# Kernel tuning notes

Measured on AMD Instinct MI355X. Metric: run time of the kernel, lower is better.

## Reference

```python
import math
import jax
import jax.numpy as jnp
from jax import lax

D_MODEL = 1024
BATCH = 8
SEQ = 2048
DEPTH = 2

HEAD_DIM = 64
GRID_W = 64
N_MEM = 256
A_HEADS = 8
A_WIDTH = A_HEADS * HEAD_DIM
A_GROUPS = ((128, 1), (512, 4), (2048, 16))
BAND_BLOCK = 64
B_HEADS = 8
B_WIDTH = B_HEADS * HEAD_DIM
B_DECAY_LORA = 64
B_ICLR_LORA = 64
B_GN_EPS = 64e-5
B_MIX_COLS = 3 * B_WIDTH + 2 * B_DECAY_LORA + 2 * B_ICLR_LORA
C_HEADS = 8
C_KV_HEADS = 2
C_REP = C_HEADS // C_KV_HEADS
C_WIDTH = C_HEADS * HEAD_DIM
C_KV_WIDTH = C_KV_HEADS * HEAD_DIM
ROPE_THETA = 10000.0
D_HEADS = 4
D_VDIM = 2 * HEAD_DIM
D_QK_WIDTH = D_HEADS * 2 * HEAD_DIM
D_V_WIDTH = D_HEADS * D_VDIM
M_HEADS = 4
M_WIDTH = M_HEADS * HEAD_DIM
NUM_BUCKETS = 32
REL_MAX_DISTANCE = 1024
QBLK = 128
N_BRANCHES = 5

A_SPLIT = (A_WIDTH, A_WIDTH, A_WIDTH, A_WIDTH)
B_SPLIT = (B_WIDTH, B_WIDTH, B_WIDTH, 2 * B_DECAY_LORA, 2 * B_ICLR_LORA, B_WIDTH)
C_SPLIT = (C_WIDTH, C_KV_WIDTH, C_KV_WIDTH, C_WIDTH)
D_SPLIT = (D_QK_WIDTH, D_QK_WIDTH, D_V_WIDTH, D_V_WIDTH)
M_SPLIT = (M_WIDTH, M_WIDTH)
BRANCH_WIDTHS = (A_WIDTH, B_WIDTH, C_WIDTH, D_V_WIDTH, M_WIDTH)

F32 = jnp.float32
NEG_INF = -1e30


def split_last(t, sizes):
    parts, start = [], 0
    for size in sizes:
        parts.append(t[..., start:start + size])
        start += size
    return parts


def to_heads(t, n_heads):
    b, s, _ = t.shape
    return t.reshape(b, s, n_heads, -1).transpose(0, 2, 1, 3)


def from_heads(t):
    b, h, s, d = t.shape
    return t.transpose(0, 2, 1, 3).reshape(b, s, h * d)


def layer_norm(t, g, b, eps=1e-5):
    tf = t.astype(F32)
    mu = jnp.mean(tf, -1, keepdims=True)
    var = jnp.mean(jnp.square(tf - mu), -1, keepdims=True)
    return ((tf - mu) * lax.rsqrt(var + eps) * g + b).astype(t.dtype)


def rms_norm(t, g, eps=1e-6):
    tf = t.astype(F32)
    return (tf * lax.rsqrt(jnp.mean(jnp.square(tf), -1, keepdims=True) + eps) * g).astype(t.dtype)


def rel_bucket(rel):
    nb = NUM_BUCKETS // 2
    max_exact = nb // 2
    n = jnp.abs(rel)
    nf = jnp.maximum(n, 1).astype(F32)
    large = max_exact + (jnp.log(nf / max_exact) / math.log(REL_MAX_DISTANCE / max_exact)
                         * (nb - max_exact)).astype(jnp.int32)
    large = jnp.minimum(large, nb - 1)
    return jnp.where(rel > 0, nb, 0) + jnp.where(n < max_exact, n, large)


def dilated_branch(q, k, v, table, window, dil):
    b, h, s, d = q.shape
    radius = window // (2 * dil)
    L = s // dil
    nblk = -(-L // BAND_BLOCK)
    lp = nblk * BAND_BLOCK
    kw = BAND_BLOCK + 2 * radius

    def strided(t):
        return t.reshape(b, h, L, dil, d).swapaxes(2, 3)

    qs = jnp.pad(strided(q), ((0, 0), (0, 0), (0, 0), (0, lp - L), (0, 0)))
    kpad = ((0, 0), (0, 0), (0, 0), (radius, radius + lp - L), (0, 0))
    ks = jnp.pad(strided(k), kpad)
    vs = jnp.pad(strided(v), kpad)
    qb = qs.reshape(b, h, dil, nblk, BAND_BLOCK, d)
    idx = (jnp.arange(nblk) * BAND_BLOCK)[:, None] + jnp.arange(kw)[None, :]
    kb = ks[:, :, :, idx]
    vb = vs[:, :, :, idx]
    off = jnp.arange(kw)[None, :] - radius - jnp.arange(BAND_BLOCK)[:, None]
    bias = jnp.moveaxis(table[rel_bucket(off * dil)], -1, 0).astype(F32)
    kpos = idx - radius
    valid = (jnp.abs(off) <= radius)[None] & ((kpos >= 0) & (kpos < L))[:, None, :]
    logits = jnp.einsum('bhrnqd,bhrnkd->bhrnqk', qb, kb).astype(F32) * (d ** -0.5) + bias[:, None, None]
    logits = jnp.where(valid, logits, NEG_INF)
    m = jnp.max(logits, -1, keepdims=True)
    e = jnp.exp(logits - m)
    den = jnp.sum(e, -1, keepdims=True)
    o = jnp.einsum('bhrnqk,bhrnkd->bhrnqd', e, vb.astype(F32)) / den
    lse = (m + jnp.log(den))[..., 0]
    o = o.reshape(b, h, dil, lp, d)[:, :, :, :L].swapaxes(2, 3).reshape(b, h, s, d)
    lse = lse.reshape(b, h, dil, lp)[..., :L].swapaxes(2, 3).reshape(b, h, s)
    return o, lse


def mixer_dilated(pa, table_a):
    q, k, v, g = split_last(pa, A_SPLIT)
    q, k, v = (to_heads(t, A_HEADS) for t in (q, k, v))
    outs, lses = [], []
    for window, dil in A_GROUPS:
        o, lse = dilated_branch(q, k, v, table_a, window, dil)
        outs.append(o)
        lses.append(lse)
    wts = jax.nn.softmax(jnp.stack(lses), axis=0)
    o = jnp.sum(wts[..., None] * jnp.stack(outs), axis=0)
    return from_heads(o).astype(pa.dtype) * jax.nn.silu(g)


def rwkv7_step(state, inp):
    r, w, k, v, a, bb = inp
    sa = jnp.einsum('bhij,bhj->bhi', state, a)
    state = state * w[:, :, None, :] + sa[..., None] * bb[:, :, None, :] + v[..., None] * k[:, :, None, :]
    return state, jnp.einsum('bhij,bhj->bhi', state, r)


def mixer_rwkv(pb, mu, w0, w_up, a0, a_up, k_k, k_a, r_k, ln_g, ln_b):
    b, s, _ = pb.shape
    xm, g = pb[..., :B_MIX_COLS], pb[..., B_MIX_COLS:]
    prev = jnp.pad(xm[:, :-1], ((0, 0), (1, 0), (0, 0)))
    nxt = jnp.pad(xm[:, 1:], ((0, 0), (0, 1), (0, 0)))
    xm = xm + mu[0] * (prev - xm) + mu[1] * (nxt - xm)
    r, k, v, wd, ad = (t.astype(F32) for t in split_last(xm, B_SPLIT[:5]))
    wd = wd.reshape(b, s, 2, B_DECAY_LORA)
    ad = ad.reshape(b, s, 2, B_ICLR_LORA)
    w_log = -jax.nn.softplus(-(w0 + jnp.einsum('bser,erc->bsec', jnp.tanh(wd), w_up))) - 0.5
    decay = jnp.exp(-jnp.exp(w_log.astype(F32)))
    a = jax.nn.sigmoid((a0 + jnp.einsum('bser,erc->bsec', ad, a_up)).astype(F32))
    kk = (k * k_k).reshape(b, s, B_HEADS, HEAD_DIM)
    kk = (kk / jnp.maximum(jnp.linalg.norm(kk, axis=-1, keepdims=True), 1e-12)).reshape(b, s, B_WIDTH)

    def seq_heads(t):
        return t.reshape(b, s, B_HEADS, HEAD_DIM).transpose(1, 0, 2, 3)

    rh, vh, ah = seq_heads(r), seq_heads(v), seq_heads(-kk)
    ys, bonuses = [], []
    for e, rev in ((0, False), (1, True)):
        ke = k * (1.0 + (a[:, :, e] - 1.0) * k_a)
        be = kk * a[:, :, e]
        xs = (rh, seq_heads(decay[:, :, e]), seq_heads(ke), vh, ah, seq_heads(be))
        _, ye = lax.scan(rwkv7_step, jnp.zeros((b, B_HEADS, HEAD_DIM, HEAD_DIM), F32), xs, reverse=rev)
        ys.append(ye)
        bonuses.append(jnp.sum((r * ke * r_k.reshape(-1)).reshape(b, s, B_HEADS, HEAD_DIM), -1, keepdims=True))
    y = (ys[0] + ys[1]).transpose(1, 0, 2, 3)
    mu_y = jnp.mean(y, -1, keepdims=True)
    var_y = jnp.mean(jnp.square(y - mu_y), -1, keepdims=True)
    gn = ((y - mu_y) * lax.rsqrt(var_y + B_GN_EPS)).reshape(b, s, B_WIDTH) * ln_g + ln_b
    bonus = ((bonuses[0] + bonuses[1]) * v.reshape(b, s, B_HEADS, HEAD_DIM)).reshape(b, s, B_WIDTH)
    return (gn + bonus).astype(pb.dtype) * jax.nn.silu(g)


def axial_rope(t, row, col):
    d = t.shape[-1]
    half = d // 2
    qtr = half // 2
    freqs = ROPE_THETA ** (-(jnp.arange(qtr, dtype=F32) / qtr))

    def rot(u, pos):
        ang = pos.astype(F32)[:, None] * freqs[None, :]
        c, sn = jnp.cos(ang), jnp.sin(ang)
        u1, u2 = u[..., :qtr], u[..., qtr:]
        return jnp.concatenate([u1 * c - u2 * sn, u1 * sn + u2 * c], -1)

    tf = t.astype(F32)
    return jnp.concatenate([rot(tf[..., :half], row), rot(tf[..., half:], col)], -1).astype(t.dtype)


def mixer_axial_gqa(pc, qn_g, kn_g, row, col):
    b, s, _ = pc.shape
    q, k, v, g = split_last(pc, C_SPLIT)
    q = axial_rope(rms_norm(q.reshape(b, s, C_HEADS, HEAD_DIM), qn_g).transpose(0, 2, 1, 3), row, col)
    k = axial_rope(rms_norm(k.reshape(b, s, C_KV_HEADS, HEAD_DIM), kn_g).transpose(0, 2, 1, 3), row, col)
    v = to_heads(v, C_KV_HEADS)
    q = q.reshape(b, C_KV_HEADS, C_REP, s, HEAD_DIM)
    scale = HEAD_DIM ** -0.5

    def block(i):
        qb = lax.dynamic_slice_in_dim(q, i * QBLK, QBLK, axis=3)
        p = jax.nn.softmax(jnp.einsum('bgrqd,bgkd->bgrqk', qb, k).astype(F32) * scale, axis=-1)
        return jnp.einsum('bgrqk,bgkd->bgrqd', p, v.astype(F32))

    o = lax.map(block, jnp.arange(s // QBLK))
    o = jnp.moveaxis(o, 0, 3).reshape(b, C_HEADS, s, HEAD_DIM)
    return from_heads(o).astype(pc.dtype) * jax.nn.silu(g)


def mixer_diff(pd, lam_params, subln_g, table_d, layer_idx):
    b, s, _ = pd.shape
    q, k, v, g = split_last(pd, D_SPLIT)
    q = q.reshape(b, s, D_HEADS, 2, HEAD_DIM).transpose(3, 0, 2, 1, 4)
    k = k.reshape(b, s, D_HEADS, 2, HEAD_DIM).transpose(3, 0, 2, 1, 4)
    v = to_heads(v, D_HEADS).astype(F32)
    lam_init = 0.8 - 0.6 * math.exp(-0.3 * layer_idx)
    lq1, lk1, lq2, lk2 = lam_params[0], lam_params[1], lam_params[2], lam_params[3]
    lam = (jnp.exp(jnp.sum(lq1 * lk1)) - jnp.exp(jnp.sum(lq2 * lk2)) + lam_init).astype(F32)
    scale = HEAD_DIM ** -0.5
    kpos = jnp.arange(s)

    def block(i):
        start = i * QBLK
        qb = lax.dynamic_slice_in_dim(q, start, QBLK, axis=3)
        rel = kpos[None, :] - (start + jnp.arange(QBLK))[:, None]
        bias = jnp.moveaxis(table_d[rel_bucket(rel)], -1, 0).astype(F32)
        p = jax.nn.softmax(jnp.einsum('cbhqd,cbhkd->cbhqk', qb, k).astype(F32) * scale + bias, axis=-1)
        return jnp.einsum('bhqk,bhkd->bhqd', p[0] - lam * p[1], v)

    o = lax.map(block, jnp.arange(s // QBLK))
    o = jnp.moveaxis(o, 0, 2).reshape(b, D_HEADS, s, D_VDIM)
    o = rms_norm(o, subln_g, eps=1e-5) * (1.0 - lam_init)
    return from_heads(o).astype(pd.dtype) * jax.nn.silu(g)


def mixer_memory(pm, mem, w_mem_kv):
    q, g = split_last(pm, M_SPLIT)
    q = to_heads(q, M_HEADS)
    km, vm = split_last(jnp.einsum('bmd,dc->bmc', mem, w_mem_kv), (M_WIDTH, M_WIDTH))
    km, vm = to_heads(km, M_HEADS), to_heads(vm, M_HEADS)
    p = jax.nn.softmax(jnp.einsum('bhqd,bhmd->bhqm', q, km).astype(F32) * (HEAD_DIM ** -0.5), axis=-1)
    o = jnp.einsum('bhqm,bhmd->bhqd', p, vm.astype(F32))
    return from_heads(o).astype(pm.dtype) * jax.nn.silu(g)


def gated_merge(h, branch_outs, w_branch, w_gate, b_gate):
    d = h.shape[-1]
    terms, start = [], 0
    for i, (o, wdt) in enumerate(zip(branch_outs, BRANCH_WIDTHS)):
        proj = jnp.einsum('bsc,cd->bsd', o, w_branch[start:start + wdt])
        gate = jax.nn.sigmoid(jnp.einsum('bsd,de->bse', h, w_gate[:, i * d:(i + 1) * d]) + b_gate[i * d:(i + 1) * d])
        terms.append(gate * proj)
        start += wdt
    return sum(terms[1:], terms[0])


def setup_inputs(seed: int = 0) -> dict:
    key = jax.random.key(seed)
    ks = jax.random.split(key, 28)
    d = D_MODEL
    in_cols = sum(A_SPLIT) + sum(B_SPLIT) + sum(C_SPLIT) + sum(D_SPLIT) + sum(M_SPLIT)
    beta = (8 * DEPTH) ** -0.25

    def nrm(k, shape, scale):
        return scale * jax.random.normal(k, shape, F32)

    w_branch = jnp.concatenate(
        [nrm(jax.random.fold_in(ks[21], i), (DEPTH, wdt, d), beta * wdt ** -0.5)
         for i, wdt in enumerate(BRANCH_WIDTHS)], axis=1)
    return {
        'x': nrm(ks[0], (BATCH, SEQ, d), 1.0),
        'mem': nrm(ks[1], (BATCH, N_MEM, d), 1.0),
        'ln_in_g': 1.0 + nrm(ks[2], (d,), 0.02),
        'ln_in_b': nrm(ks[3], (d,), 0.02),
        'rel_bias': nrm(ks[4], (NUM_BUCKETS, A_HEADS + D_HEADS), 0.5),
        'w_in': nrm(ks[5], (DEPTH, d, in_cols), d ** -0.5),
        'shift_mu': jax.random.uniform(ks[6], (DEPTH, 2, B_MIX_COLS), F32, 0.0, 0.5),
        'rwkv_w0': jax.random.uniform(ks[7], (DEPTH, 2, B_WIDTH), F32, -6.5, -1.0),
        'rwkv_w_up': nrm(ks[8], (DEPTH, 2, B_DECAY_LORA, B_WIDTH), 0.1),
        'rwkv_a0': nrm(ks[9], (DEPTH, 2, B_WIDTH), 0.1),
        'rwkv_a_up': nrm(ks[10], (DEPTH, 2, B_ICLR_LORA, B_WIDTH), 0.5 * B_ICLR_LORA ** -0.5),
        'rwkv_k_k': 0.85 + nrm(ks[11], (DEPTH, B_WIDTH), 0.05),
        'rwkv_k_a': 1.0 + nrm(ks[12], (DEPTH, B_WIDTH), 0.05),
        'rwkv_r_k': nrm(ks[13], (DEPTH, B_HEADS, HEAD_DIM), 0.1),
        'rwkv_ln_g': 1.0 + nrm(ks[14], (DEPTH, B_WIDTH), 0.02),
        'rwkv_ln_b': nrm(ks[15], (DEPTH, B_WIDTH), 0.02),
        'c_qnorm_g': 1.0 + nrm(ks[16], (DEPTH, HEAD_DIM), 0.02),
        'c_knorm_g': 1.0 + nrm(ks[17], (DEPTH, HEAD_DIM), 0.02),
        'd_lambda': nrm(ks[18], (DEPTH, 4, HEAD_DIM), 0.1),
        'd_subln_g': 1.0 + nrm(ks[19], (DEPTH, D_VDIM), 0.02),
        'w_mem_kv': nrm(ks[20], (DEPTH, d, 2 * M_WIDTH), d ** -0.5),
        'w_branch': w_branch,
        'w_gate': nrm(ks[22], (DEPTH, d, N_BRANCHES * d), d ** -0.5),
        'b_gate': nrm(ks[23], (DEPTH, N_BRANCHES * d), 0.1),
        'w_out': nrm(ks[24], (DEPTH, d, d), beta * d ** -0.5),
        'ln_g': 1.0 + nrm(ks[25], (DEPTH, d), 0.02),
        'ln_b': nrm(ks[26], (DEPTH, d), 0.02),
    }


def reference(x, mem, ln_in_g, ln_in_b, rel_bias, w_in, shift_mu, rwkv_w0, rwkv_w_up, rwkv_a0,
              rwkv_a_up, rwkv_k_k, rwkv_k_a, rwkv_r_k, rwkv_ln_g, rwkv_ln_b, c_qnorm_g, c_knorm_g,
              d_lambda, d_subln_g, w_mem_kv, w_branch, w_gate, b_gate, w_out, ln_g, ln_b):
    s = x.shape[1]
    rows = s // GRID_W
    row = jnp.repeat(jnp.arange(rows, dtype=jnp.int32), GRID_W)
    col = jnp.tile(jnp.arange(GRID_W, dtype=jnp.int32), rows)
    table_a = rel_bias[:, :A_HEADS]
    table_d = rel_bias[:, A_HEADS:]
    alpha = (2 * DEPTH) ** 0.25
    mixer_sizes = (sum(A_SPLIT), sum(B_SPLIT), sum(C_SPLIT), sum(D_SPLIT), sum(M_SPLIT))
    h = layer_norm(x, ln_in_g, ln_in_b)
    for l in range(DEPTH):
        p = jnp.einsum('bsd,dc->bsc', h, w_in[l])
        pa, pb, pc, pd, pm = split_last(p, mixer_sizes)
        o_a = mixer_dilated(pa, table_a)
        o_b = mixer_rwkv(pb, shift_mu[l], rwkv_w0[l], rwkv_w_up[l], rwkv_a0[l], rwkv_a_up[l],
                         rwkv_k_k[l], rwkv_k_a[l], rwkv_r_k[l], rwkv_ln_g[l], rwkv_ln_b[l])
        o_c = mixer_axial_gqa(pc, c_qnorm_g[l], c_knorm_g[l], row, col)
        o_d = mixer_diff(pd, d_lambda[l], d_subln_g[l], table_d, l)
        o_m = mixer_memory(pm, mem, w_mem_kv[l])
        y = gated_merge(h, (o_a, o_b, o_c, o_d, o_m), w_branch[l], w_gate[l], b_gate[l])
        out = jnp.einsum('bsd,de->bse', y, w_out[l])
        h = layer_norm(alpha * h + out, ln_g[l], ln_b[l])
    return h
```

## Files before the change

### kernel.hip

```cpp
#include <hip/hip_runtime.h>
#include <hip/hip_cooperative_groups.h>
#include <stdint.h>
#include <stdio.h>
namespace cg = cooperative_groups;

#ifndef MEGA
#define MEGA 1
#endif
#ifndef DUP_PHASE
#define DUP_PHASE 0
#endif

#define DEVI __device__ __forceinline__
typedef unsigned short bf16_t;
typedef short bf16x8 __attribute__((ext_vector_type(8)));
typedef float f32x4 __attribute__((ext_vector_type(4)));
typedef float f32x2 __attribute__((ext_vector_type(2)));
typedef unsigned u32x4 __attribute__((ext_vector_type(4)));
typedef unsigned u32x2 __attribute__((ext_vector_type(2)));
typedef __bf16 bf16x2_t __attribute__((ext_vector_type(2)));

constexpr int S = 2048, DM = 1024, NBATCH = 8, T_ALL = NBATCH * S;
constexpr int NB = 4, TC = NB * S, NCHUNK = NBATCH / NB;
constexpr int PC = 8192;
constexpr int A_Q = 0, A_K = 512, A_V = 1024, A_G = 1536;
constexpr int B_R = 2048, B_K = 2560, B_V = 3072, B_WD = 3584, B_AD = 3712, B_G = 3840;
constexpr int C_Q = 4352, C_K = 4864, C_V = 4992, C_G = 5120;
constexpr int D_Q = 5632, D_K = 6144, D_V = 6656, D_G = 7168;
constexpr int M_Q = 7680, M_G = 7936;
constexpr int NMEM = 256;
constexpr float LOG2E = 1.4426950408889634f;
constexpr float NEGBIG = -1e30f;
constexpr int LDS_CTRL = 73728;
constexpr int LDS_BYTES_C = LDS_CTRL + 64;

constexpr size_t MiB = 1u << 20;
constexpr size_t WS_CTL = 0;
constexpr size_t WS_TAB = 1 * MiB;
constexpr size_t WS_WIN = 2 * MiB;
constexpr size_t WS_WGATE = 18 * MiB;
constexpr size_t WS_WBR = 28 * MiB;
constexpr size_t WS_WOUT = 32 * MiB + 512 * 1024;
constexpr size_t WS_WMEM = 36 * MiB + 512 * 1024;
constexpr size_t WS_MEMB = 38 * MiB + 512 * 1024;
constexpr size_t WS_MEMKV = 42 * MiB + 512 * 1024;
constexpr size_t WS_HB = 46 * MiB + 512 * 1024;
constexpr size_t WS_P = 78 * MiB + 512 * 1024;
constexpr size_t WS_AT = 206 * MiB + 512 * 1024;
constexpr size_t WS_LSE = 230 * MiB + 512 * 1024;
constexpr size_t WS_YS = 231 * MiB + 256 * 1024;
constexpr size_t WS_BON = 247 * MiB + 256 * 1024;
constexpr size_t WS_STATS = 248 * MiB;
constexpr size_t WS_BONP = 250 * MiB;
constexpr size_t WS_END = 252 * MiB;
constexpr int TB_COS = 0, TB_SIN = 1024, TB_BD = 2048  , TB_BA = 2048 + 16384  , TB_LAM = 2048 + 16384 + 6144  , TB_BA2 = 24640  ;

struct Params {
  const float* in[27];
  float* out;
  unsigned char* ws;
};

#define LAUNDER_S(x) asm volatile("" : "+s"(x))
#define GAS __attribute__((address_space(1)))
#define LAUNDER_GP(x) do { size_t o_ = 0; asm volatile("" : "+s"(o_)); x += o_; } while (0)
#define LAUNDER_V(x) asm volatile("" : "+v"(x))
DEVI unsigned pk2(float lo, float hi) { f32x2 v = {lo, hi}; return __builtin_bit_cast(unsigned, __builtin_convertvector(v, bf16x2_t)); }
DEVI float bflo(unsigned u) { return __uint_as_float(u << 16); }
DEVI float bfhi(unsigned u) { return __uint_as_float(u & 0xffff0000u); }
DEVI float bf1(bf16_t b) { return __uint_as_float(((unsigned)b) << 16); }
DEVI float rcp_f(float x) { return __builtin_amdgcn_rcpf(x); }
DEVI float silu_f(float x) { return x * rcp_f(1.f + __expf(-x)); }
DEVI float sigmoid_f(float x) { return rcp_f(1.f + __expf(-x)); }
DEVI float wave_sum(float v) {
#pragma unroll
  for (int o = 1; o < 64; o <<= 1) v += __shfl_xor(v, o);
  return v;
}
DEVI float row16_sum(float v) {
  v += __int_as_float(__builtin_amdgcn_update_dpp(0, __float_as_int(v), 0x128, 0xf, 0xf, false));
  v += __int_as_float(__builtin_amdgcn_update_dpp(0, __float_as_int(v), 0x124, 0xf, 0xf, false));
  v += __int_as_float(__builtin_amdgcn_update_dpp(0, __float_as_int(v), 0x122, 0xf, 0xf, false));
  v += __int_as_float(__builtin_amdgcn_update_dpp(0, __float_as_int(v), 0x121, 0xf, 0xf, false));
  return v;
}
#define ATTN_WAIT_BARRIER(N) do { asm volatile("s_waitcnt vmcnt(" #N ")" ::: "memory"); asm volatile("s_waitcnt lgkmcnt(0)" ::: "memory"); __builtin_amdgcn_s_barrier(); } while (0)
DEVI f32x4 mfma16(bf16x8 a, bf16x8 b, f32x4 c) { return __builtin_amdgcn_mfma_f32_16x16x32_bf16(a, b, c, 0, 0, 0); }

DEVI int rel_bucket(int rel) {
  int n = rel < 0 ? -rel : rel;
  int b;
  if (n < 8) b = n; else if (n < 15) b = 8; else if (n < 27) b = 9; else if (n < 50) b = 10; else if (n < 91) b = 11;
  else if (n < 166) b = 12; else if (n < 305) b = 13; else if (n < 559) b = 14; else b = 15;
  return (rel > 0 ? 16 : 0) + b;
}

DEVI void tconv_tile(const float* __restrict__ src, int K, int N, bf16_t* __restrict__ dst, int ldd, int tile, float* lds) {
  int tid = threadIdx.x; LAUNDER_V(tid);
  const int ntn = N >> 6, tk = tile / ntn, tn = tile - tk * ntn, k0 = tk * 64, n0 = tn * 64;
  {
    const int cx = tid & 63, ry = tid >> 6;
#pragma unroll
    for (int i = 0; i < 16; ++i) { const int k = 4 * i + ry; lds[k * 65 + cx] = src[(size_t)(k0 + k) * N + n0 + cx]; }
  }
  __syncthreads();
  {
    const int kx = tid & 7, ny = tid >> 3;
#pragma unroll
    for (int i = 0; i < 2; ++i) {
      const int n = ny + 32 * i; const float* s = lds + (8 * kx) * 65 + n;
      u32x4 o; o.x = pk2(s[0], s[65]); o.y = pk2(s[130], s[195]); o.z = pk2(s[260], s[325]); o.w = pk2(s[390], s[455]);
      *(u32x4*)(dst + (size_t)(n0 + n) * ldd + k0 + 8 * kx) = o;
    }
  }
  __syncthreads();
}

DEVI void convert_layer_weights(const Params& p, int l, int first, int stride, float* lds, int last = 16 * 128 + 16 * 80 + 36 * 16 + 16 * 16) {
  unsigned char* ws = p.ws;
  const float* w_in = p.in[5] + (size_t)l * 1024 * 8192;
  const float* w_gate = p.in[22] + (size_t)l * 1024 * 5120;
  const float* w_br = p.in[21] + (size_t)l * 2304 * 1024;
  const float* w_out = p.in[24] + (size_t)l * 1024 * 1024;
  constexpr int T_IN = 16 * 128, T_G = 16 * 80, T_B = 36 * 16, T_O = 16 * 16;
  for (int it = first; it < last; it += stride) {
    int r = it;
    if (r < T_IN) { tconv_tile(w_in, 1024, 8192, (bf16_t*)(ws + WS_WIN), 1024, r, lds); continue; } r -= T_IN;
    if (r < T_G) { tconv_tile(w_gate, 1024, 5120, (bf16_t*)(ws + WS_WGATE), 1024, r, lds); continue; } r -= T_G;
    if (r < T_B) { tconv_tile(w_br, 2304, 1024, (bf16_t*)(ws + WS_WBR), 2304, r, lds); continue; } r -= T_B;
    tconv_tile(w_out, 1024, 1024, (bf16_t*)(ws + WS_WOUT) + (size_t)l * 1024 * 1024, 1024, r, lds);
  }
}

DEVI void phase_setup(const Params& p, char* ldsc) {
  float* lds = (float*)ldsc;
  unsigned char* ws = p.ws;
  LAUNDER_GP(ws);
  int tid = threadIdx.x; LAUNDER_V(tid);
  const int lane = tid & 63, wave = tid >> 6, G = gridDim.x, bid = blockIdx.x;
  convert_layer_weights(p, 0, bid, G, lds);
  for (int it = bid; it < 2 * 128; it += G) {
    const int l = it >> 7;
    tconv_tile(p.in[20] + (size_t)l * 1024 * 512, 1024, 512, (bf16_t*)(ws + WS_WMEM) + (size_t)l * 512 * 1024, 1024, it & 127, lds);
  }
  {
    const float* x = p.in[0]; const float* g = p.in[2]; const float* b = p.in[3];
    bf16_t* hb = (bf16_t*)(ws + WS_HB);
    for (int row = bid * 4 + wave; row < T_ALL; row += G * 4) {
      const f32x4* xr = (const f32x4*)(x + (size_t)row * DM) + lane;
      f32x4 v[4]; float s = 0.f;
#pragma unroll
      for (int j = 0; j < 4; ++j) { v[j] = xr[64 * j]; s += (v[j].x + v[j].y) + (v[j].z + v[j].w); }
      const float mean = wave_sum(s) * (1.f / DM); float s2 = 0.f;
#pragma unroll
      for (int j = 0; j < 4; ++j) { v[j] = v[j] - mean; s2 += (v[j].x * v[j].x + v[j].y * v[j].y) + (v[j].z * v[j].z + v[j].w * v[j].w); }
      const float rstd = rsqrtf(wave_sum(s2) * (1.f / DM) + 1e-5f);
#pragma unroll
      for (int j = 0; j < 4; ++j) {
        const f32x4 gg = ((const f32x4*)g)[lane + 64 * j], bb = ((const f32x4*)b)[lane + 64 * j];
        f32x4 o = v[j] * rstd * gg + bb;
        ((f32x4*)(p.out + (size_t)row * DM))[lane + 64 * j] = o;
        u32x2 w; w.x = pk2(o.x, o.y); w.y = pk2(o.z, o.w);
        ((u32x2*)(hb + (size_t)row * DM))[lane + 64 * j] = w;
      }
    }
  }
  {
    const float* mem = p.in[1]; bf16_t* mb = (bf16_t*)(ws + WS_MEMB);
    for (int i = bid * 256 + tid; i < NBATCH * NMEM * DM / 8; i += G * 256) {
      const f32x4 a = ((const f32x4*)mem)[2 * i], b = ((const f32x4*)mem)[2 * i + 1];
      u32x4 o; o.x = pk2(a.x, a.y); o.y = pk2(a.z, a.w); o.z = pk2(b.x, b.y); o.w = pk2(b.z, b.w);
      ((u32x4*)mb)[i] = o;
    }
  }
  {
    float* tab = (float*)(ws + WS_TAB);
    const float* rel_bias = p.in[4];
    const int gt = bid * 256 + tid, GT = G * 256;
    for (int i = gt; i < 1024; i += GT) {
      const int pos = i >> 4, c = i & 15;
      const float freq = powf(10000.f, -(float)c / 16.f);
      const float ang = (float)pos * freq;
      tab[TB_COS + i] = cosf(ang); tab[TB_SIN + i] = sinf(ang);
    }
    for (int i = gt; i < 4 * 4096; i += GT) {
      const int h = i >> 12, idx = i & 4095, rel = idx - 2047;
      tab[TB_BD + i] = (idx < 4095) ? rel_bias[rel_bucket(rel) * 12 + 8 + h] * LOG2E : 0.f;
    }
    for (int i = gt; i < 3 * 8 * 256; i += GT) {
      const int gi = i >> 11, h = (i >> 8) & 7, idx = i & 255, off = idx - 128;
      const int dil = gi == 0 ? 1 : (gi == 1 ? 4 : 16);
      const bool ok = off >= -64 && off <= 64;
      tab[TB_BA + i] = ok ? rel_bias[rel_bucket(off * dil) * 12 + h] * LOG2E : NEGBIG;
    }
    for (int i = gt; i < 3 * 8 * 384; i += GT) {
      const int gi = i / 3072, rem = i - gi * 3072, h = rem / 384, idx = rem - h * 384, off = idx - 192;
      const int dil = gi == 0 ? 1 : (gi == 1 ? 4 : 16);
      const bool ok = off >= -64 && off <= 64;
      tab[TB_BA2 + i] = ok ? rel_bias[rel_bucket(off * dil) * 12 + h] * LOG2E : 2.f * NEGBIG;
    }
    if (gt < 2) {
      const float* dl = p.in[18] + (size_t)gt * 256;
      float s1 = 0.f, s2 = 0.f;
      for (int j = 0; j < 64; ++j) { s1 += dl[j] * dl[64 + j]; s2 += dl[128 + j] * dl[192 + j]; }
      const float lam_init = 0.8f - 0.6f * expf(-0.3f * (float)gt);
      tab[TB_LAM + gt] = expf(s1) - expf(s2) + lam_init;
    }
  }
}

template <bool LOWREG = false>
DEVI void gemm_core(const bf16_t* __restrict__ Ag, int lda, const bf16_t* __restrict__ Bg, int ldb, int nk, f32x4 (&acc)[4][4], char* lds) {
  int tid = threadIdx.x;
  asm volatile("" : "+v"(tid));
  const int lane = tid & 63, wave = tid >> 6, wm = wave >> 1, wn = wave & 1;
  char* As = lds; char* Bs = lds + 32768;
  const int srow = 8 * wave + (lane >> 3), sch = (lane & 7) ^ (lane >> 3);
  const bf16_t* ap = Ag + (size_t)srow * lda + sch * 8;
  const bf16_t* bp = Bg + (size_t)srow * ldb + sch * 8;
#pragma unroll
  for (int i = 0; i < 4; ++i) {
    __builtin_amdgcn_global_load_lds((const unsigned*)(ap + (size_t)(32 * i) * lda), (unsigned*)(As + (4 * i + wave) * 1024), 16, 0, 0);
    __builtin_amdgcn_global_load_lds((const unsigned*)(bp + (size_t)(32 * i) * ldb), (unsigned*)(Bs + (4 * i + wave) * 1024), 16, 0, 0);
  }
  asm volatile("s_waitcnt vmcnt(0)" ::: "memory");
  __syncthreads();
  const int frow = (lane & 15) * 128, fg = lane >> 4, fx = lane & 7;
  for (int kt = 0; kt < nk; ++kt) {
    const int cur = kt & 1;
    if (kt + 1 < nk) {
      ap += 64; bp += 64;
      char* Aw = As + (cur ^ 1) * 16384; char* Bw = Bs + (cur ^ 1) * 16384;
#pragma unroll
      for (int i = 0; i < 4; ++i) {
        __builtin_amdgcn_global_load_lds((const unsigned*)(ap + (size_t)(32 * i) * lda), (unsigned*)(Aw + (4 * i + wave) * 1024), 16, 0, 0);
        __builtin_amdgcn_global_load_lds((const unsigned*)(bp + (size_t)(32 * i) * ldb), (unsigned*)(Bw + (4 * i + wave) * 1024), 16, 0, 0);
      }
    }
    const char* Ab = As + cur * 16384 + wm * 8192 + frow;
    const char* Bb = Bs + cur * 16384 + wn * 8192 + frow;
#pragma unroll
    for (int ks = 0; ks < 2; ++ks) {
      const int co = ((4 * ks + fg) ^ fx) << 4;
      bf16x8 af[4], bf[4];
#pragma unroll
      for (int i = 0; i < 4; ++i) { af[i] = *(const bf16x8*)(Ab + i * 2048 + co); bf[i] = *(const bf16x8*)(Bb + i * 2048 + co); }
#pragma unroll
      for (int j = 0; j < 4; ++j)
#pragma unroll
        for (int i = 0; i < 4; ++i) acc[j][i] = mfma16(bf[j], af[i], acc[j][i]);
      if (LOWREG) __builtin_amdgcn_sched_barrier(0);
    }
    asm volatile("s_waitcnt vmcnt(0)" ::: "memory");
    __syncthreads();
  }
}

DEVI void zero_acc(f32x4 (&acc)[4][4]) {
#pragma unroll
  for (int j = 0; j < 4; ++j)
#pragma unroll
    for (int i = 0; i < 4; ++i) acc[j][i] = (f32x4){0.f, 0.f, 0.f, 0.f};
}

DEVI void gemm_core_256(const bf16_t* __restrict__ Ag, int lda, const bf16_t* __restrict__ Bg, int ldb, int nk, f32x4 (&acc)[4][8], char* lds) {
  int tid = threadIdx.x;
  asm volatile("" : "+v"(tid));
  const int lane = tid & 63, wave = tid >> 6, wm = wave >> 1, wn = wave & 1;
  char* As = lds; char* Bs = lds + 49152;
  const int srow = lane >> 2, sch = (lane & 3) ^ ((lane >> 3) & 3);
  const bf16_t* ap = Ag + (size_t)(16 * wave + srow) * lda + sch * 8;
  const bf16_t* bp = Bg + (size_t)(16 * wave + srow) * ldb + sch * 8;
#pragma unroll
  for (int st = 0; st < 2; ++st) {
#pragma unroll
    for (int i = 0; i < 4; ++i) __builtin_amdgcn_global_load_lds((const unsigned*)(ap + (size_t)(64 * i) * lda), (unsigned*)(As + st * 16384 + (4 * i + wave) * 1024), 16, 0, 0);
#pragma unroll
    for (int i = 0; i < 2; ++i) __builtin_amdgcn_global_load_lds((const unsigned*)(bp + (size_t)(64 * i) * ldb), (unsigned*)(Bs + st * 8192 + (4 * i + wave) * 1024), 16, 0, 0);
    ap += 32; bp += 32;
  }
  ATTN_WAIT_BARRIER(6);
  const int q = lane & 15, g = lane >> 4;
  const int foff = q * 64 + ((g ^ ((q >> 1) & 3)) << 4);
  int slot = 0;
  for (int kt = 0; kt < nk; ++kt) {
    if (kt + 2 < nk) {
      int ns = slot + 2; if (ns >= 3) ns -= 3;
      char* Aw = As + ns * 16384; char* Bw = Bs + ns * 8192;
#pragma unroll
      for (int i = 0; i < 4; ++i) __builtin_amdgcn_global_load_lds((const unsigned*)(ap + (size_t)(64 * i) * lda), (unsigned*)(Aw + (4 * i + wave) * 1024), 16, 0, 0);
#pragma unroll
      for (int i = 0; i < 2; ++i) __builtin_amdgcn_global_load_lds((const unsigned*)(bp + (size_t)(64 * i) * ldb), (unsigned*)(Bw + (4 * i + wave) * 1024), 16, 0, 0);
      ap += 32; bp += 32;
    }
    const char* Ab = As + slot * 16384 + wm * 8192 + foff;
    const char* Bb = Bs + slot * 8192 + wn * 4096 + foff;
    bf16x8 bf[4];
#pragma unroll
    for (int j = 0; j < 4; ++j) bf[j] = *(const bf16x8*)(Bb + j * 1024);
#pragma unroll
    for (int i = 0; i < 8; ++i) {
      const bf16x8 af = *(const bf16x8*)(Ab + i * 1024);
#pragma unroll
      for (int j = 0; j < 4; ++j) acc[j][i] = mfma16(bf[j], af, acc[j][i]);
    }
    if (kt + 2 < nk) ATTN_WAIT_BARRIER(6); else ATTN_WAIT_BARRIER(0);
    ++slot; if (slot >= 3) slot = 0;
  }
}

template <int MODE>
DEVI void gemm_core_probe(const bf16_t* __restrict__ Ag, int lda, const bf16_t* __restrict__ Bg, int ldb, int nk, f32x4 (&acc)[4][4], char* lds) {
  int tid = threadIdx.x;
  asm volatile("" : "+v"(tid));
  const int lane = tid & 63, wave = tid >> 6, wm = wave >> 1, wn = wave & 1;
  char* As = lds; char* Bs = lds + 32768;
  const int srow = 8 * wave + (lane >> 3), sch = (lane & 7) ^ (lane >> 3);
  const bf16_t* ap = Ag + (size_t)srow * lda + sch * 8;
  const bf16_t* bp = Bg + (size_t)srow * ldb + sch * 8;
#pragma unroll
  for (int i = 0; i < 4; ++i) {
    __builtin_amdgcn_global_load_lds((const unsigned*)(ap + (size_t)(32 * i) * lda), (unsigned*)(As + (4 * i + wave) * 1024), 16, 0, 0);
    __builtin_amdgcn_global_load_lds((const unsigned*)(bp + (size_t)(32 * i) * ldb), (unsigned*)(Bs + (4 * i + wave) * 1024), 16, 0, 0);
  }
  asm volatile("s_waitcnt vmcnt(0)" ::: "memory");
  __syncthreads();
  const int frow = (lane & 15) * 128, fg = lane >> 4, fx = lane & 7;
  for (int kt = 0; kt < nk; ++kt) {
    const int cur = kt & 1;
    if (kt + 1 < nk && MODE != 1) {
      ap += 64; bp += 64;
      char* Aw = As + (cur ^ 1) * 16384; char* Bw = Bs + (cur ^ 1) * 16384;
#pragma unroll
      for (int i = 0; i < 4; ++i) {
        __builtin_amdgcn_global_load_lds((const unsigned*)(ap + (size_t)(32 * i) * lda), (unsigned*)(Aw + (4 * i + wave) * 1024), 16, 0, 0);
        __builtin_amdgcn_global_load_lds((const unsigned*)(bp + (size_t)(32 * i) * ldb), (unsigned*)(Bw + (4 * i + wave) * 1024), 16, 0, 0);
      }
    }
    const char* Ab = As + cur * 16384 + wm * 8192 + frow;
    const char* Bb = Bs + cur * 16384 + wn * 8192 + frow;
#pragma unroll
    for (int ks = 0; ks < (MODE == 2 ? 0 : 2); ++ks) {
      const int co = ((4 * ks + fg) ^ fx) << 4;
      bf16x8 af[4], bf[4];
#pragma unroll
      for (int i = 0; i < 4; ++i) { af[i] = *(const bf16x8*)(Ab + i * 2048 + co); bf[i] = *(const bf16x8*)(Bb + i * 2048 + co); }
#pragma unroll
      for (int j = 0; j < 4; ++j)
#pragma unroll
        for (int i = 0; i < 4; ++i) acc[j][i] = mfma16(bf[j], af[i], acc[j][i]);

    }
    asm volatile("s_waitcnt vmcnt(0)" ::: "memory");
    __syncthreads();
  }
}


template <int MODE>
DEVI void p_tile_probe(const Params& p, int l, int c, int mp, int np, char* lds) {
  unsigned char* ws = p.ws;
  LAUNDER_GP(ws);
  const bf16_t* HB = (const bf16_t*)(ws + WS_HB) + (size_t)c * TC * DM;
  const bf16_t* WIN = (const bf16_t*)(ws + WS_WIN);
  f32x4 acc[4][4]; zero_acc(acc);
  gemm_core_probe<MODE>(HB + (size_t)(mp * 128) * DM, DM, WIN + (size_t)(np * 128) * DM, DM, 16, acc, lds);
#pragma unroll
  for (int j = 0; j < 4; ++j)
#pragma unroll
    for (int i = 0; i < 4; ++i) asm volatile("" :: "v"(acc[j][i]));
}
DEVI void ln_apply_rows(const struct Params& p, int l, int c, int first, int stride, int last = TC / 4);
DEVI void p_tile(const Params& p, int l, int c, int mp, int np, char* lds) {
  unsigned char* ws = p.ws;
  LAUNDER_GP(ws);
  int t2_ = threadIdx.x; LAUNDER_V(t2_);
  const int lane = t2_ & 63, wave = t2_ >> 6, wm = wave >> 1, wn = wave & 1, q = lane & 15, g = lane >> 4;
  const bf16_t* HB = (const bf16_t*)(ws + WS_HB) + (size_t)c * TC * DM;
  const bf16_t* WIN = (const bf16_t*)(ws + WS_WIN);
  bf16_t* P = (bf16_t*)(ws + WS_P);
  const float* tab = (const float*)(ws + WS_TAB);
  const int m0 = mp * 128, n0 = np * 128;
  f32x4 acc[4][4]; zero_acc(acc);
  gemm_core(HB + (size_t)m0 * DM, DM, WIN + (size_t)n0 * DM, DM, 16, acc, lds);
  const int ncol0 = n0 + wn * 64;
  if (ncol0 >= C_Q && ncol0 < C_V) {
    const float* gain = (ncol0 < C_K ? p.in[16] : p.in[17]) + (size_t)l * 64;
    float gn[4][4];
#pragma unroll
    for (int j = 0; j < 4; ++j)
#pragma unroll
      for (int r = 0; r < 4; ++r) gn[j][r] = gain[16 * j + 4 * g + r];
#pragma unroll
    for (int i = 0; i < 4; ++i) {
      float ss = 0.f;
#pragma unroll
      for (int j = 0; j < 4; ++j)
#pragma unroll
        for (int r = 0; r < 4; ++r) ss += acc[j][i][r] * acc[j][i][r];
      ss += __shfl_xor(ss, 16); ss += __shfl_xor(ss, 32);
      const float rinv = rsqrtf(ss * (1.f / 64.f) + 1e-6f);
      const int t = (m0 + wm * 64 + 16 * i + q) & (S - 1), prow = t >> 6, pcol = t & 63;
      const f32x4 cr = *(const f32x4*)(tab + TB_COS + prow * 16 + 4 * g), sr = *(const f32x4*)(tab + TB_SIN + prow * 16 + 4 * g);
      const f32x4 cc = *(const f32x4*)(tab + TB_COS + pcol * 16 + 4 * g), sc = *(const f32x4*)(tab + TB_SIN + pcol * 16 + 4 * g);
#pragma unroll
      for (int r = 0; r < 4; ++r) {
        const float u1 = acc[0][i][r] * rinv * gn[0][r], u2 = acc[1][i][r] * rinv * gn[1][r];
        const float w1 = acc[2][i][r] * rinv * gn[2][r], w2 = acc[3][i][r] * rinv * gn[3][r];
        acc[0][i][r] = u1 * cr[r] - u2 * sr[r]; acc[1][i][r] = u1 * sr[r] + u2 * cr[r];
        acc[2][i][r] = w1 * cc[r] - w2 * sc[r]; acc[3][i][r] = w1 * sc[r] + w2 * cc[r];
      }
    }
  }
  char* wl = lds + wave * 8704;
#pragma unroll
  for (int i = 0; i < 4; ++i)
#pragma unroll
    for (int j = 0; j < 4; ++j) { u32x2 w; w.x = pk2(acc[j][i][0], acc[j][i][1]); w.y = pk2(acc[j][i][2], acc[j][i][3]); *(u32x2*)(wl + (16 * i + q) * 136 + (16 * j + 4 * g) * 2) = w; }
  bf16_t* ob = P + (size_t)(m0 + wm * 64) * PC + ncol0;
#pragma unroll
  for (int k = 0; k < 8; ++k) {
    const int idx = lane + 64 * k, row = idx >> 3, ch = idx & 7;
    const u32x2 lo = *(const u32x2*)(wl + row * 136 + ch * 16), hi = *(const u32x2*)(wl + row * 136 + ch * 16 + 8);
    *(u32x4*)(ob + (size_t)row * PC + ch * 8) = (u32x4){lo.x, lo.y, hi.x, hi.y};
  }
}
DEVI void memkv_tile(const Params& p, int e, char* lds) {
  unsigned char* ws = p.ws;
  LAUNDER_GP(ws);
  int t2_ = threadIdx.x; LAUNDER_V(t2_);
  const int lane = t2_ & 63, wave = t2_ >> 6, wm = wave >> 1, wn = wave & 1, q = lane & 15, g = lane >> 4;
  const int ll = e >> 6, mp = (e >> 2) & 15, np = e & 3;
  const int m0 = mp * 128, n0 = np * 128;
  f32x4 acc[4][4]; zero_acc(acc);
  gemm_core((const bf16_t*)(ws + WS_MEMB) + (size_t)m0 * DM, DM, (const bf16_t*)(ws + WS_WMEM) + (size_t)ll * 512 * 1024 + (size_t)n0 * DM, DM, 16, acc, lds);
  bf16_t* O = (bf16_t*)(ws + WS_MEMKV) + (size_t)ll * 2048 * 512;
#pragma unroll
  for (int i = 0; i < 4; ++i) {
    bf16_t* rowp = O + (size_t)(m0 + wm * 64 + 16 * i + q) * 512 + n0 + wn * 64 + 4 * g;
#pragma unroll
    for (int j = 0; j < 4; ++j) { u32x2 w; w.x = pk2(acc[j][i][0], acc[j][i][1]); w.y = pk2(acc[j][i][2], acc[j][i][3]); *(u32x2*)(rowp + 16 * j) = w; }
  }
}

typedef short v4i16_t __attribute__((ext_vector_type(4)));
template <int NDT>
DEVI void attn_stage(const bf16_t* Kb, size_t kstride, const bf16_t* Vb, size_t vstride, int kpos0, char* Kl, char* Vl) {
  int tid = threadIdx.x; asm volatile("" : "+v"(tid));
  const int lane = tid & 63, wave = tid >> 6;
#pragma unroll
  for (int i = 0; i < 2; ++i) {
    const int key = 8 * (4 * i + wave) + (lane >> 3), ch = (lane & 7) ^ (lane >> 3);
    __builtin_amdgcn_global_load_lds((const unsigned*)(Kb + (ptrdiff_t)(kpos0 + key) * (ptrdiff_t)kstride + ch * 8), (unsigned*)(Kl + (4 * i + wave) * 1024), 16, 0, 0);
  }
  if (NDT == 4) {
#pragma unroll
    for (int i = 0; i < 2; ++i) {
      const int key = 8 * (4 * i + wave) + (lane >> 3), cp = lane & 7;
      const int cl = ((((cp >> 1) ^ ((key >> 1) & 3)) << 1) | (cp & 1));
      __builtin_amdgcn_global_load_lds((const unsigned*)(Vb + (ptrdiff_t)(kpos0 + key) * (ptrdiff_t)vstride + cl * 8), (unsigned*)(Vl + (4 * i + wave) * 1024), 16, 0, 0);
    }
  } else {
#pragma unroll
    for (int i = 0; i < 4; ++i) {
      const int key = 4 * (4 * i + wave) + (lane >> 4), cp = lane & 15;
      const int cl = ((((cp >> 1) ^ (key & 7)) << 1) | (cp & 1));
      __builtin_amdgcn_global_load_lds((const unsigned*)(Vb + (ptrdiff_t)(kpos0 + key) * (ptrdiff_t)vstride + cl * 8), (unsigned*)(Vl + (4 * i + wave) * 1024), 16, 0, 0);
    }
  }
}

template <int NDT, int NQS, bool HASTAB, int RING>
DEVI void attn_pass(const bf16_t* Qb, size_t qstride, const bf16_t* Kb, size_t kstride, const bf16_t* Vb, size_t vstride,
                    int kt_lo, int kt_hi, int kbase, int qpos0, const float* tab, int tab_off, char* lds,
                    f32x4 (&o)[NDT][NQS], float (&m_run)[NQS], float (&l_run)[NQS]) {
  int tid_ = threadIdx.x; asm volatile("" : "+v"(tid_));
  const int lane = tid_ & 63, wave = tid_ >> 6, q = lane & 15, g = lane >> 4;
  const int qw = wave * 16 * NQS;
  constexpr int VB_BYTES = NDT * 2048, ROWB = NDT * 32;
  static_assert(RING == 2 || RING == 3, "ring depth");
  char* Kl = lds; char* Vl = lds + RING * 8192;
  bf16x8 qf[NQS][2];
#pragma unroll
  for (int qs = 0; qs < NQS; ++qs)
#pragma unroll
    for (int ks = 0; ks < 2; ++ks) qf[qs][ks] = *(const bf16x8*)(Qb + (size_t)(qw + 16 * qs + q) * qstride + 32 * ks + 8 * g);
#pragma unroll
  for (int dt = 0; dt < NDT; ++dt)
#pragma unroll
    for (int qs = 0; qs < NQS; ++qs) o[dt][qs] = (f32x4){0.f, 0.f, 0.f, 0.f};
#pragma unroll
  for (int qs = 0; qs < NQS; ++qs) { m_run[qs] = NEGBIG; l_run[qs] = 0.f; }
  const float sc = 0.125f * LOG2E;
  const int n = kt_hi - kt_lo;
  attn_stage<NDT>(Kb, kstride, Vb, vstride, kbase + 64 * kt_lo, Kl, Vl);
  if (RING == 3) {
    if (n > 1) { attn_stage<NDT>(Kb, kstride, Vb, vstride, kbase + 64 * (kt_lo + 1), Kl + 8192, Vl + VB_BYTES); if (NDT == 4) ATTN_WAIT_BARRIER(4); else ATTN_WAIT_BARRIER(6); }
    else ATTN_WAIT_BARRIER(0);
  } else ATTN_WAIT_BARRIER(0);
  const int frow = q * 128, fx = lane & 7;
  const int qq = q >> 2, pp = lane & 3;
  const int vrow = 4 * g + qq;
  const int vsw = (NDT == 4) ? ((vrow >> 1) & 3) : (vrow & 7);
  const int vbase = vrow * ROWB + 8 * pp;
  int slot = 0;
  for (int i = 0; i < n; ++i) {
    if (i + RING - 1 < n) {
      int ns = slot + RING - 1; if (ns >= RING) ns -= RING;
      attn_stage<NDT>(Kb, kstride, Vb, vstride, kbase + 64 * (kt_lo + i + RING - 1), Kl + ns * 8192, Vl + ns * VB_BYTES);
    }
    const int kt = kt_lo + i;
    const char* Kc = Kl + slot * 8192 + frow;
    const char* Vc = Vl + slot * VB_BYTES + vbase;
    f32x4 s[4][NQS];
#pragma unroll
    for (int k4 = 0; k4 < 4; ++k4)
#pragma unroll
      for (int qs = 0; qs < NQS; ++qs) s[k4][qs] = (f32x4){0.f, 0.f, 0.f, 0.f};
#pragma unroll
    for (int ks = 0; ks < 2; ++ks) {
      const int co = ((4 * ks + g) ^ fx) << 4;
#pragma unroll
      for (int k4 = 0; k4 < 4; ++k4) {
        const bf16x8 kf = *(const bf16x8*)(Kc + k4 * 2048 + co);
#pragma unroll
        for (int qs = 0; qs < NQS; ++qs) s[k4][qs] = mfma16(kf, qf[qs][ks], s[k4][qs]);
      }
    }
    bf16x8 pf[NQS][2];
#pragma unroll
    for (int qs = 0; qs < NQS; ++qs) {
      float tm = NEGBIG;
      if (HASTAB) {
        const float* tp = tab + (kbase + 64 * kt + 4 * g) - (qpos0 + qw + 16 * qs + q) + tab_off;
#pragma unroll
        for (int k4 = 0; k4 < 4; ++k4)
#pragma unroll
          for (int r = 0; r < 4; ++r) { const float x = s[k4][qs][r] * sc + tp[16 * k4 + r]; s[k4][qs][r] = x; tm = fmaxf(tm, x); }
      } else {
#pragma unroll
        for (int k4 = 0; k4 < 4; ++k4)
#pragma unroll
          for (int r = 0; r < 4; ++r) { const float x = s[k4][qs][r] * sc; s[k4][qs][r] = x; tm = fmaxf(tm, x); }
      }
      tm = fmaxf(tm, __shfl_xor(tm, 16)); tm = fmaxf(tm, __shfl_xor(tm, 32));
      const float mn = fmaxf(m_run[qs], tm);
      const float alpha = __builtin_amdgcn_exp2f(m_run[qs] - mn);
      m_run[qs] = mn;
      float ls = 0.f;
#pragma unroll
      for (int k4 = 0; k4 < 4; ++k4)
#pragma unroll
        for (int r = 0; r < 4; ++r) { const float pv = __builtin_amdgcn_exp2f(s[k4][qs][r] - mn); s[k4][qs][r] = pv; ls += pv; }
      l_run[qs] = l_run[qs] * alpha + ls;
      if (__builtin_amdgcn_ballot_w64(alpha != 1.f) != 0ull) {
#pragma unroll
        for (int dt = 0; dt < NDT; ++dt) o[dt][qs] = o[dt][qs] * alpha;
      }
#pragma unroll
      for (int kb = 0; kb < 2; ++kb) {
        u32x4 w;
        w.x = pk2(s[2 * kb][qs][0], s[2 * kb][qs][1]); w.y = pk2(s[2 * kb][qs][2], s[2 * kb][qs][3]);
        w.z = pk2(s[2 * kb + 1][qs][0], s[2 * kb + 1][qs][1]); w.w = pk2(s[2 * kb + 1][qs][2], s[2 * kb + 1][qs][3]);
        pf[qs][kb] = __builtin_bit_cast(bf16x8, w);
      }
    }
#pragma unroll
    for (int kb = 0; kb < 2; ++kb) {
#pragma unroll
      for (int dt = 0; dt < NDT; ++dt) {
        const char* vp = Vc + (32 * kb) * ROWB + ((dt ^ vsw) << 5);
        const v4i16_t v0 = __builtin_amdgcn_ds_read_tr16_b64_v4i16((__attribute__((address_space(3))) v4i16_t*)vp);
        const v4i16_t v1 = __builtin_amdgcn_ds_read_tr16_b64_v4i16((__attribute__((address_space(3))) v4i16_t*)(vp + 16 * ROWB));
        bf16x8 vf; vf[0] = v0[0]; vf[1] = v0[1]; vf[2] = v0[2]; vf[3] = v0[3]; vf[4] = v1[0]; vf[5] = v1[1]; vf[6] = v1[2]; vf[7] = v1[3];
#pragma unroll
        for (int qs = 0; qs < NQS; ++qs) o[dt][qs] = mfma16(vf, pf[qs][kb], o[dt][qs]);
      }
    }
    if (RING == 3 && i + 2 < n) { if (NDT == 4) ATTN_WAIT_BARRIER(4); else ATTN_WAIT_BARRIER(6); }
    else ATTN_WAIT_BARRIER(0);
    ++slot; if (slot >= RING) slot = 0;
  }
#pragma unroll
  for (int qs = 0; qs < NQS; ++qs) { float l = l_run[qs]; l += __shfl_xor(l, 16); l += __shfl_xor(l, 32); l_run[qs] = l; }
}

DEVI void attn_tile_CM(const Params& p, int l, int c, int tile, bool isM, char* lds, int dry) {
  unsigned char* ws = p.ws;
  LAUNDER_GP(ws);
  bf16_t* P = (bf16_t*)(ws + WS_P);
  int tid_ = threadIdx.x; asm volatile("" : "+v"(tid_));
  const int lane = tid_ & 63, wave = tid_ >> 6, q = lane & 15, g = lane >> 4;
  f32x4 o[4][2]; float m_run[2], l_run[2];
  int b, h, qt, gcol;
  if (!isM) {
    b = tile >> 7; h = (tile >> 4) & 7; qt = tile & 15; gcol = C_G + 64 * h;
    const bf16_t* base = P + (size_t)(b * S) * PC;
    attn_pass<4, 2, false, 3>(base + (size_t)(128 * qt) * PC + C_Q + 64 * h, PC, base + C_K + 64 * (h >> 2), PC, base + C_V + 64 * (h >> 2), PC,
                           0, 32, 0, 128 * qt, nullptr, 0, lds, o, m_run, l_run);
  } else {
    b = tile >> 6; h = (tile >> 4) & 3; qt = tile & 15; gcol = M_G + 64 * h;
    const bf16_t* base = P + (size_t)(b * S) * PC;
    const bf16_t* kv = (const bf16_t*)(ws + WS_MEMKV) + (size_t)l * 2048 * 512 + (size_t)((c * NB + b) * NMEM) * 512;
    attn_pass<4, 2, false, 3>(base + (size_t)(128 * qt) * PC + M_Q + 64 * h, PC, kv + 64 * h, 512, kv + 256 + 64 * h, 512,
                           0, 4, 0, 128 * qt, nullptr, 0, lds, o, m_run, l_run);
  }
#pragma unroll
  for (int qs = 0; qs < 2; ++qs) {
    const float inv = 1.f / l_run[qs];
    bf16_t* rowp = P + (size_t)(b * S + 128 * qt + wave * 32 + 16 * qs + q) * PC + gcol + 4 * g;
#pragma unroll
    for (int dt = 0; dt < 4; ++dt) {
      const u32x2 gt = *(const u32x2*)(rowp + 16 * dt);
      u32x2 w;
      w.x = pk2(o[dt][qs][0] * inv * silu_f(bflo(gt.x)), o[dt][qs][1] * inv * silu_f(bfhi(gt.x)));
      w.y = pk2(o[dt][qs][2] * inv * silu_f(bflo(gt.y)), o[dt][qs][3] * inv * silu_f(bfhi(gt.y)));
      if (!dry) *(u32x2*)(rowp + 16 * dt) = w;
    }
  }
}

DEVI void attn_tile_D(const Params& p, int l, int c, int tile, char* lds, int dry) {
  unsigned char* ws = p.ws;
  LAUNDER_GP(ws);
  bf16_t* P = (bf16_t*)(ws + WS_P);
  const float* tabg = (const float*)(ws + WS_TAB);
  int tid = threadIdx.x; asm volatile("" : "+v"(tid));
  const int lane = tid & 63, wave = tid >> 6, q = lane & 15, g = lane >> 4;
  const int b = tile >> 7, h = (tile >> 5) & 3, qt = tile & 31;
  float* tl = (float*)(lds + 65536);
  for (int i = tid; i < 1408; i += 256) tl[i] = tabg[TB_BD + h * 4096 + (i - 703 + 2047)];
  const float bias_neg = tabg[TB_BD + h * 4096 + 2047 - 1000], bias_pos = tabg[TB_BD + h * 4096 + 2047 + 1000];
  __syncthreads();
  const bf16_t* base = P + (size_t)(b * S) * PC;
  const bf16_t* Kb = base + D_K + 128 * h;
  const bf16_t* Vb = base + D_V + 128 * h;
  const int qrow = 64 * qt + wave * 16 + q;
  const float lam = tabg[TB_LAM + l];
  const float lam_init = 0.8f - 0.6f * __expf(-0.3f * (float)l);
  bf16x8 qf[2][2];
#pragma unroll
  for (int mp = 0; mp < 2; ++mp)
#pragma unroll
    for (int ks = 0; ks < 2; ++ks) qf[mp][ks] = *(const bf16x8*)(base + (size_t)qrow * PC + D_Q + 128 * h + 64 * mp + 32 * ks + 8 * g);
  f32x4 o[2][8];
#pragma unroll
  for (int mp = 0; mp < 2; ++mp)
#pragma unroll
    for (int dt = 0; dt < 8; ++dt) o[mp][dt] = (f32x4){0.f, 0.f, 0.f, 0.f};
  float m_run[2] = {NEGBIG, NEGBIG}, l_run[2] = {0.f, 0.f};
  const float sc = 0.125f * LOG2E;
  auto stage = [&](int kt, int slot) {
    char* Kl = lds + slot * 16384; char* Vl = lds + 32768 + slot * 16384;
#pragma unroll
    for (int i = 0; i < 4; ++i) {
      const int key = 4 * (4 * i + wave) + (lane >> 4), cp = lane & 15;
      const int ck = cp ^ (key & 15);
      __builtin_amdgcn_global_load_lds((const unsigned*)(Kb + (size_t)(64 * kt + key) * PC + ck * 8), (unsigned*)(Kl + (4 * i + wave) * 1024), 16, 0, 0);
      const int cv = ((((cp >> 1) ^ (key & 7)) << 1) | (cp & 1));
      __builtin_amdgcn_global_load_lds((const unsigned*)(Vb + (size_t)(64 * kt + key) * PC + cv * 8), (unsigned*)(Vl + (4 * i + wave) * 1024), 16, 0, 0);
    }
  };
  stage(0, 0);
  ATTN_WAIT_BARRIER(0);
  const int qq = q >> 2, pp = lane & 3, vrow = 4 * g + qq, vsw = vrow & 7, vbase = vrow * 256 + 8 * pp;
  for (int kt = 0; kt < 32; ++kt) {
    const int slot = kt & 1;
    if (kt + 1 < 32) stage(kt + 1, slot ^ 1);
    const char* Kc = lds + slot * 16384 + q * 256;
    const char* Vc = lds + 32768 + slot * 16384 + vbase;
    f32x4 s[2][4];
#pragma unroll
    for (int mp = 0; mp < 2; ++mp)
#pragma unroll
      for (int k4 = 0; k4 < 4; ++k4) s[mp][k4] = (f32x4){0.f, 0.f, 0.f, 0.f};
#pragma unroll
    for (int mp = 0; mp < 2; ++mp)
#pragma unroll
      for (int ks = 0; ks < 2; ++ks) {
        const int co = ((8 * mp + 4 * ks + g) ^ q) << 4;
#pragma unroll
        for (int k4 = 0; k4 < 4; ++k4) s[mp][k4] = mfma16(*(const bf16x8*)(Kc + k4 * 4096 + co), qf[mp][ks], s[mp][k4]);
      }
    f32x4 bs[4];
    const int d0 = 64 * kt - 64 * qt;
    if (d0 - 63 >= 559 || d0 + 63 <= -559) {
      const float bc = (d0 > 0) ? bias_pos : bias_neg;
#pragma unroll
      for (int k4 = 0; k4 < 4; ++k4) bs[k4] = (f32x4){bc, bc, bc, bc};
    } else {
      const float* tp = tl + (64 * kt + 4 * g) - qrow + 703;
#pragma unroll
      for (int k4 = 0; k4 < 4; ++k4)
#pragma unroll
        for (int r = 0; r < 4; ++r) bs[k4][r] = tp[16 * k4 + r];
    }
    bf16x8 pf[2][2];
#pragma unroll
    for (int mp = 0; mp < 2; ++mp) {
      float tm = NEGBIG;
#pragma unroll
      for (int k4 = 0; k4 < 4; ++k4)
#pragma unroll
        for (int r = 0; r < 4; ++r) { const float x = s[mp][k4][r] * sc + bs[k4][r]; s[mp][k4][r] = x; tm = fmaxf(tm, x); }
      tm = fmaxf(tm, __shfl_xor(tm, 16)); tm = fmaxf(tm, __shfl_xor(tm, 32));
      const float mn = fmaxf(m_run[mp], tm);
      const float alpha = __builtin_amdgcn_exp2f(m_run[mp] - mn);
      m_run[mp] = mn;
      float ls = 0.f;
#pragma unroll
      for (int k4 = 0; k4 < 4; ++k4)
#pragma unroll
        for (int r = 0; r < 4; ++r) { const float pv = __builtin_amdgcn_exp2f(s[mp][k4][r] - mn); s[mp][k4][r] = pv; ls += pv; }
      l_run[mp] = l_run[mp] * alpha + ls;
      if (__builtin_amdgcn_ballot_w64(alpha != 1.f) != 0ull) {
#pragma unroll
        for (int dt = 0; dt < 8; ++dt) o[mp][dt] = o[mp][dt] * alpha;
      }
#pragma unroll
      for (int kb = 0; kb < 2; ++kb) {
        u32x4 w;
        w.x = pk2(s[mp][2 * kb][0], s[mp][2 * kb][1]); w.y = pk2(s[mp][2 * kb][2], s[mp][2 * kb][3]);
        w.z = pk2(s[mp][2 * kb + 1][0], s[mp][2 * kb + 1][1]); w.w = pk2(s[mp][2 * kb + 1][2], s[mp][2 * kb + 1][3]);
        pf[mp][kb] = __builtin_bit_cast(bf16x8, w);
      }
    }
#pragma unroll
    for (int kb = 0; kb < 2; ++kb)
#pragma unroll
      for (int dt = 0; dt < 8; ++dt) {
        const char* vp = Vc + (32 * kb) * 256 + ((dt ^ vsw) << 5);
        const v4i16_t v0 = __builtin_amdgcn_ds_read_tr16_b64_v4i16((__attribute__((address_space(3))) v4i16_t*)vp);
        const v4i16_t v1 = __builtin_amdgcn_ds_read_tr16_b64_v4i16((__attribute__((address_space(3))) v4i16_t*)(vp + 16 * 256));
        bf16x8 vf; vf[0] = v0[0]; vf[1] = v0[1]; vf[2] = v0[2]; vf[3] = v0[3]; vf[4] = v1[0]; vf[5] = v1[1]; vf[6] = v1[2]; vf[7] = v1[3];
        o[0][dt] = mfma16(vf, pf[0][kb], o[0][dt]);
        o[1][dt] = mfma16(vf, pf[1][kb], o[1][dt]);
      }
    ATTN_WAIT_BARRIER(0);
  }
#pragma unroll
  for (int mp = 0; mp < 2; ++mp) { float lsum = l_run[mp]; lsum += __shfl_xor(lsum, 16); lsum += __shfl_xor(lsum, 32); l_run[mp] = lsum; }
  const float* sg = p.in[19] + (size_t)l * 128;
  {
    const float i1 = rcp_f(l_run[0]), i2 = lam * rcp_f(l_run[1]);
    float ss = 0.f;
#pragma unroll
    for (int dt = 0; dt < 8; ++dt) {
      o[0][dt] = o[0][dt] * i1 - o[1][dt] * i2;
#pragma unroll
      for (int r = 0; r < 4; ++r) ss += o[0][dt][r] * o[0][dt][r];
    }
    ss += __shfl_xor(ss, 16); ss += __shfl_xor(ss, 32);
    const float rs = rsqrtf(ss * (1.f / 128.f) + 1e-5f) * (1.f - lam_init);
    bf16_t* rowp = P + (size_t)(b * S + qrow) * PC + D_G + 128 * h + 4 * g;
#pragma unroll
    for (int dt = 0; dt < 8; ++dt) {
      const u32x2 gt = *(const u32x2*)(rowp + 16 * dt);
      const f32x4 sgv = *(const f32x4*)(sg + 16 * dt + 4 * g);
      u32x2 w;
      w.x = pk2(o[0][dt][0] * rs * sgv[0] * silu_f(bflo(gt.x)), o[0][dt][1] * rs * sgv[1] * silu_f(bfhi(gt.x)));
      w.y = pk2(o[0][dt][2] * rs * sgv[2] * silu_f(bflo(gt.y)), o[0][dt][3] * rs * sgv[3] * silu_f(bfhi(gt.y)));
      if (!dry) *(u32x2*)(rowp + 16 * dt) = w;
    }
  }
}

DEVI void attn_tile_A(const Params& p, int l, int c, int tile, char* lds) {
  unsigned char* ws = p.ws;
  LAUNDER_GP(ws);
  bf16_t* P = (bf16_t*)(ws + WS_P);
  const float* tabg = (const float*)(ws + WS_TAB);
  int tid = threadIdx.x; asm volatile("" : "+v"(tid));
  const int lane = tid & 63, wave = tid >> 6, q = lane & 15, g = lane >> 4;
  const int gi = tile >> 9, idx = tile & 511, b = idx >> 7, h = (idx >> 4) & 7, rn = idx & 15;
  const int dsh = 2 * gi, dil = 1 << dsh, nb2 = 16 >> dsh;
  const int r = rn / nb2, n2 = rn - r * nb2;
  float* tl = (float*)(lds + 49152);
  for (int i = tid; i < 384; i += 256) tl[i] = tabg[TB_BA2 + (gi * 8 + h) * 384 + i];
  __syncthreads();
  const bf16_t* base = P + (size_t)(b * S + r) * PC;
  const size_t st = (size_t)dil * PC;
  f32x4 o[4][2]; float m_run[2], l_run[2];
  const int kt_lo = (n2 == 0) ? 1 : 0, kt_hi = (n2 == nb2 - 1) ? 3 : 4;
  attn_pass<4, 2, true, 3>(base + (size_t)(128 * n2) * st + A_Q + 64 * h, st, base + A_K + 64 * h, st, base + A_V + 64 * h, st,
                           kt_lo, kt_hi, 128 * n2 - 64, 128 * n2, tl, 192, lds, o, m_run, l_run);
  bf16_t* AT = (bf16_t*)(ws + WS_AT) + (size_t)gi * TC * 512;
  float* LSE = (float*)(ws + WS_LSE) + (size_t)gi * TC * 8;
#pragma unroll
  for (int qs = 0; qs < 2; ++qs) {
    const int ell = 128 * n2 + wave * 32 + 16 * qs + q;
    const size_t tok = (size_t)(b * S) + (size_t)ell * dil + r;
    const float inv = rcp_f(l_run[qs]);
#pragma unroll
    for (int dt = 0; dt < 4; ++dt) {
      u32x2 w; w.x = pk2(o[dt][qs][0] * inv, o[dt][qs][1] * inv); w.y = pk2(o[dt][qs][2] * inv, o[dt][qs][3] * inv);
      *(u32x2*)(AT + tok * 512 + 64 * h + 16 * dt + 4 * g) = w;
    }
    if (g == 0) LSE[tok * 8 + h] = m_run[qs] + log2f(l_run[qs]);
  }
}

DEVI bf16x8 frag_lo(const f32x4 v) { u32x4 w; w.x = pk2(v[0], v[1]); w.y = pk2(v[2], v[3]); w.z = 0u; w.w = 0u; return __builtin_bit_cast(bf16x8, w); }
DEVI void scan_item(const Params& p, int l, int c, int item, char* lds) {
  unsigned char* ws = p.ws;
  LAUNDER_GP(ws);
  const bf16_t* P = (const bf16_t*)(ws + WS_P);
  int tid = threadIdx.x; asm volatile("" : "+v"(tid));
  const int lane = tid & 63, wave = tid >> 6, q = lane & 15, g = lane >> 4;
  const int e = item & 1, h = (item >> 1) & 7, b = item >> 4;
  const int ul = tid >> 4, cg = tid & 15;
  constexpr int STGB = 10240, IMGB = 17664;
  char* IMG0 = lds + 2 * STGB;
  float* MU = (float*)(lds + 2 * STGB + 2 * IMGB);
  for (int i = tid; i < 512; i += 256) { char* ib = IMG0 + (i >> 8) * IMGB; ((unsigned*)(ib + 12288))[i & 255] = 0u; ((unsigned*)(ib + 14336))[i & 255] = 0u; }
  const f32x4 k_k = *(const f32x4*)(p.in[11] + (size_t)l * 512 + 64 * h + 4 * cg);
  const int cl = 16 * wave + q;
  const float w0c = p.in[7][(size_t)l * 1024 + e * 512 + 64 * h + cl];
  const float a0c = p.in[9][(size_t)l * 1024 + e * 512 + 64 * h + cl];
  const float k_ac = p.in[12][(size_t)l * 512 + 64 * h + cl];
  const float r_kc = p.in[13][(size_t)l * 512 + 64 * h + cl];
  bf16x8 wuf[2], auf[2];
  {
    const float* wup = p.in[8] + (size_t)l * 2 * 64 * 512 + (size_t)e * 64 * 512 + 64 * h + 16 * wave + q;
    const float* aup = p.in[10] + (size_t)l * 2 * 64 * 512 + (size_t)e * 64 * 512 + 64 * h + 16 * wave + q;
#pragma unroll
    for (int ks = 0; ks < 2; ++ks) {
      u32x4 w, a;
#pragma unroll
      for (int jj = 0; jj < 4; ++jj) {
        const int rho = 32 * ks + 8 * g + 2 * jj;
        w[jj] = pk2(wup[(size_t)rho * 512], wup[(size_t)(rho + 1) * 512]);
        a[jj] = pk2(aup[(size_t)rho * 512], aup[(size_t)(rho + 1) * 512]);
      }
      wuf[ks] = __builtin_bit_cast(bf16x8, w); auf[ks] = __builtin_bit_cast(bf16x8, a);
    }
  }
  const bf16_t* Pb = P + (size_t)(b * S) * PC;
  bf16_t* YS = (bf16_t*)(ws + WS_YS) + (size_t)e * TC * 512 + (size_t)(b * S) * 512 + 64 * h + 16 * wave + q;
  float* BONP = (float*)(ws + WS_BONP) + (size_t)e * TC * 32 + (size_t)(b * S) * 32 + h * 4 + wave;
  f32x4 ST[4];
#pragma unroll
  for (int jt = 0; jt < 4; ++jt) ST[jt] = (f32x4){0.f, 0.f, 0.f, 0.f};
  {
    const float* mu = p.in[6] + (size_t)l * 2 * 1792;
    for (int i = tid; i < 640; i += 256) {
      const int s2 = i / 320, j = i - s2 * 320, seg = j >> 6, ch = j & 63;
      const int col = (seg == 0 ? 0 : seg == 1 ? 512 : seg == 2 ? 1024 : seg == 3 ? 1536 : 1664) + (seg < 3 ? 64 * h : 64 * e) + ch;
      MU[i] = mu[s2 * 1792 + col];
    }
  }
  __syncthreads();
  const int tl_ = (e == 0) ? ul : (15 - ul);
  const int pB = 32 * (cl >> 5) + 8 * ((cl >> 2) & 3) + 4 * ((cl >> 4) & 1) + (cl & 3);
  u32x2 pre[2][15];
  auto issue_loads = [&](int chunk, int sl) {
    const int t = ((e == 0) ? 16 * chunk : (S - 16 - 16 * chunk)) + tl_;
    const int tm = t > 0 ? t - 1 : 0, tp = t < S - 1 ? t + 1 : S - 1;
#pragma unroll
    for (int seg = 0; seg < 5; ++seg) {
      const int col = (seg == 0 ? B_R : seg == 1 ? B_K : seg == 2 ? B_V : seg == 3 ? B_WD : B_AD) + (seg < 3 ? 64 * h : 64 * e) + 4 * cg;
      pre[sl][3 * seg + 1] = *(const u32x2*)(Pb + (size_t)t * PC + col);
      pre[sl][3 * seg + 0] = *(const u32x2*)(Pb + (size_t)tm * PC + col);
      pre[sl][3 * seg + 2] = *(const u32x2*)(Pb + (size_t)tp * PC + col);
    }
  };
  float xv[2][4];
  auto stage1 = [&](int ch, int sl) {
    char* sb = lds + sl * STGB;
    const int t = ((e == 0) ? 16 * ch : (S - 16 - 16 * ch)) + tl_;
    const float zm = (t > 0) ? 1.f : 0.f, zp = (t < S - 1) ? 1.f : 0.f;
    float xs[5][4];
#pragma unroll
    for (int seg = 0; seg < 5; ++seg) {
      const u32x2 cm = pre[sl][3 * seg], c0 = pre[sl][3 * seg + 1], cp = pre[sl][3 * seg + 2];
      const float x0[4] = {bflo(c0.x), bfhi(c0.x), bflo(c0.y), bfhi(c0.y)};
      const float xm[4] = {bflo(cm.x) * zm, bfhi(cm.x) * zm, bflo(cm.y) * zm, bfhi(cm.y) * zm};
      const float xp[4] = {bflo(cp.x) * zp, bfhi(cp.x) * zp, bflo(cp.y) * zp, bfhi(cp.y) * zp};
      const f32x4 m0 = *(const f32x4*)(MU + 64 * seg + 4 * cg), m1 = *(const f32x4*)(MU + 320 + 64 * seg + 4 * cg);
#pragma unroll
      for (int j = 0; j < 4; ++j) xs[seg][j] = x0[j] + m0[j] * (xm[j] - x0[j]) + m1[j] * (xp[j] - x0[j]);
    }
    float th[4];
#pragma unroll
    for (int j = 0; j < 4; ++j) th[j] = 1.f - 2.f * rcp_f(1.f + __expf(2.f * xs[3][j]));
    u32x2 w; w.x = pk2(th[0], th[1]); w.y = pk2(th[2], th[3]);
    *(u32x2*)(sb + (ul * 64 + 4 * cg) * 2) = w;
    u32x2 a; a.x = pk2(xs[4][0], xs[4][1]); a.y = pk2(xs[4][2], xs[4][3]);
    *(u32x2*)(sb + 2048 + (ul * 64 + 4 * cg) * 2) = a;
    f32x4 kk; float ss = 0.f;
#pragma unroll
    for (int j = 0; j < 4; ++j) { kk[j] = xs[1][j] * k_k[j]; ss += kk[j] * kk[j]; xv[sl][j] = xs[2][j]; }
    ss = row16_sum(ss);
    kk = kk * rcp_f(fmaxf(sqrtf(ss), 1e-12f));
    u32x2 wr; wr.x = pk2(xs[0][0], xs[0][1]); wr.y = pk2(xs[0][2], xs[0][3]);
    u32x2 wk; wk.x = pk2(xs[1][0], xs[1][1]); wk.y = pk2(xs[1][2], xs[1][3]);
    u32x2 wkk; wkk.x = pk2(kk[0], kk[1]); wkk.y = pk2(kk[2], kk[3]);
    *(u32x2*)(sb + 4096 + (ul * 64 + 4 * cg) * 2) = wr;
    *(u32x2*)(sb + 6144 + (ul * 64 + 4 * cg) * 2) = wk;
    *(u32x2*)(sb + 8192 + (ul * 64 + 4 * cg) * 2) = wkk;
  };
  auto stage2 = [&](int ch, int sl) {
    const char* sb = lds + sl * STGB; char* ib = IMG0 + sl * IMGB;
    const bf16_t* LAw = (const bf16_t*)sb; const bf16_t* LAa = (const bf16_t*)(sb + 2048);
    const bf16_t* XR = (const bf16_t*)(sb + 4096); const bf16_t* XK = (const bf16_t*)(sb + 6144); const bf16_t* XKK = (const bf16_t*)(sb + 8192);
    const int tlo = (e == 0) ? 16 * ch : (S - 16 - 16 * ch);
    char* AT = ib; char* RT = ib + 2048; char* BT = ib + 4096; char* KT = ib + 6144; char* BK = ib + 8192; char* VI = ib + 15360; float* GC = (float*)(ib + 17408);
#pragma unroll
    for (int j = 0; j < 4; ++j) *(bf16_t*)(VI + (4 * cg + j) * 32 + ul * 2) = (bf16_t)(pk2(xv[sl][j], 0.f) & 0xffffu);
    f32x4 aw = (f32x4){0.f, 0.f, 0.f, 0.f}, aa = aw;
#pragma unroll
    for (int ks = 0; ks < 2; ++ks) {
      const bf16x8 fw = *(const bf16x8*)(LAw + q * 64 + 32 * ks + 8 * g);
      const bf16x8 fa = *(const bf16x8*)(LAa + q * 64 + 32 * ks + 8 * g);
      aw = mfma16(fw, wuf[ks], aw); aa = mfma16(fa, auf[ks], aa);
    }
    float lw[4], G[4], av[4], bv[4], kv[4], rv[4], bo[4];
#pragma unroll
    for (int r = 0; r < 4; ++r) {
      const int tau = 4 * g + r;
      const float rr = bf1(XR[tau * 64 + cl]), kx = bf1(XK[tau * 64 + cl]), kkx = bf1(XKK[tau * 64 + cl]);
      const float xw = -(w0c + aw[r]);
      const float sp = fmaxf(xw, 0.f) + __logf(1.f + __expf(-fabsf(xw)));
      lw[r] = -__expf(-sp - 0.5f);
      const float asg = rcp_f(1.f + __expf(-(a0c + aa[r])));
      const float ke = kx * (1.f + (asg - 1.f) * k_ac);
      av[r] = -kkx; bv[r] = kkx * asg; kv[r] = ke; rv[r] = rr;
      bo[r] = rr * ke * r_kc;
    }
    G[0] = lw[0]; G[1] = G[0] + lw[1]; G[2] = G[1] + lw[2]; G[3] = G[2] + lw[3];
    float t2 = G[3];
    { float x = __shfl_up(t2, 16); if (lane >= 16) t2 += x; x = __shfl_up(t2, 32); if (lane >= 32) t2 += x; }
    const float offs = t2 - G[3];
    const float Ga = __shfl(t2, q + 48);
    const float gC = __expf(Ga);
    float bh[4], kh[4];
#pragma unroll
    for (int r = 0; r < 4; ++r) {
      const int tau = 4 * g + r;
      const float Gr = G[r] + offs;
      const float eG = __expf(Gr), eGm1 = __expf(Gr - lw[r]), enG = __expf(-Gr), eGC = gC * enG;
      *(bf16_t*)(AT + tau * 128 + pB * 2) = (bf16_t)(pk2(av[r] * eGm1, 0.f) & 0xffffu);
      *(bf16_t*)(RT + tau * 128 + pB * 2) = (bf16_t)(pk2(rv[r] * eG, 0.f) & 0xffffu);
      *(bf16_t*)(BT + tau * 128 + pB * 2) = (bf16_t)(pk2(bv[r] * enG, 0.f) & 0xffffu);
      *(bf16_t*)(KT + tau * 128 + pB * 2) = (bf16_t)(pk2(kv[r] * enG, 0.f) & 0xffffu);
      bh[r] = bv[r] * eGC; kh[r] = kv[r] * eGC;
      const float bs = row16_sum(bo[r]);
      if (q == 0) BONP[(size_t)(tlo + ((e == 0) ? tau : (15 - tau))) * 32] = bs;
    }
    { u32x4 w; w.x = pk2(bh[0], bh[1]); w.y = pk2(bh[2], bh[3]); w.z = pk2(kh[0], kh[1]); w.w = pk2(kh[2], kh[3]); *(u32x4*)(BK + cl * 64 + g * 16) = w; }
    if (g == 0) GC[cl] = gC;
  };
  auto stage5 = [&](char* ib, int rot) {
    const int wv = wave ^ rot;
    const char* AT = ib; const char* RT = ib + 2048; const char* BT = ib + 4096; const char* KT = ib + 6144; char* MKA = ib + 12288; char* MBK = ib + 13312; char* TTI = ib + 14336;
    const char* Aimg = (wv < 2) ? AT : RT;
    const char* Bimg = (wv & 1) ? KT : BT;
    f32x4 m = (f32x4){0.f, 0.f, 0.f, 0.f};
#pragma unroll
    for (int kb = 0; kb < 2; ++kb) m = mfma16(*(const bf16x8*)(Aimg + q * 128 + kb * 64 + g * 16), *(const bf16x8*)(Bimg + q * 128 + kb * 64 + g * 16), m);
#pragma unroll
    for (int r = 0; r < 4; ++r) { const int tau = 4 * g + r; const bool keep = (wv < 2) ? (q < tau) : (q <= tau); m[r] = keep ? m[r] : 0.f; }
    if (wv == 0) {
      f32x4 L = m, LT = (f32x4){0.f, 0.f, 0.f, 0.f};
#pragma unroll
      for (int kb = 0; kb < 2; ++kb) LT = mfma16(*(const bf16x8*)(BT + q * 128 + kb * 64 + g * 16), *(const bf16x8*)(AT + q * 128 + kb * 64 + g * 16), LT);
      f32x4 Pm, PT;
#pragma unroll
      for (int r = 0; r < 4; ++r) { const int sg = 4 * g + r; LT[r] = (sg < q) ? LT[r] : 0.f; const float id = (sg == q) ? 1.f : 0.f; Pm[r] = L[r] + id; PT[r] = LT[r] + id; }
      const f32x4 z4 = (f32x4){0.f, 0.f, 0.f, 0.f};
      const f32x4 L2 = mfma16(frag_lo(LT), frag_lo(L), z4), L2T = mfma16(frag_lo(L), frag_lo(LT), z4);
      const f32x4 P1 = mfma16(frag_lo(PT), frag_lo(L2), Pm), P1T = mfma16(frag_lo(L2), frag_lo(PT), PT);
      const f32x4 L4 = mfma16(frag_lo(L2T), frag_lo(L2), z4), L4T = mfma16(frag_lo(L2), frag_lo(L2T), z4);
      const f32x4 P2 = mfma16(frag_lo(P1T), frag_lo(L4), P1), P2T = mfma16(frag_lo(L4), frag_lo(P1T), P1T);
      const f32x4 L8 = mfma16(frag_lo(L4T), frag_lo(L4), z4);
      const f32x4 P3 = mfma16(frag_lo(P2T), frag_lo(L8), P2);
#pragma unroll
      for (int r = 0; r < 4; ++r) *(bf16_t*)(TTI + (4 * g + r) * 64 + (q >> 2) * 16 + (q & 3) * 2) = (bf16_t)(pk2(P3[r], 0.f) & 0xffffu);
    } else {
      char* img = (wv == 1) ? MKA : MBK;
      const int off = (wv == 2) ? 0 : 8;
#pragma unroll
      for (int r = 0; r < 4; ++r) *(bf16_t*)(img + (4 * g + r) * 64 + (q >> 2) * 16 + off + (q & 3) * 2) = (bf16_t)(pk2(m[r], 0.f) & 0xffffu);
    }
  };
  auto stage6 = [&](int ch, const char* ib) {
    const int tlo = (e == 0) ? 16 * ch : (S - 16 - 16 * ch);
    const char* AT = ib; const char* RT = ib + 2048; const char* BK = ib + 8192; const char* MKA = ib + 12288; const char* MBK = ib + 13312; const char* TTI = ib + 14336;
    const char* VI = ib + 15360; const float* GC = (const float*)(ib + 17408);
    const u32x2 vv = *(const u32x2*)(VI + (16 * wave + q) * 32 + g * 8);
    bf16x8 sf[2];
#pragma unroll
    for (int kb = 0; kb < 2; ++kb) {
      u32x4 w; w.x = pk2(ST[2 * kb][0], ST[2 * kb][1]); w.y = pk2(ST[2 * kb][2], ST[2 * kb][3]);
      w.z = pk2(ST[2 * kb + 1][0], ST[2 * kb + 1][1]); w.w = pk2(ST[2 * kb + 1][2], ST[2 * kb + 1][3]);
      sf[kb] = __builtin_bit_cast(bf16x8, w);
    }
    f32x4 ax = (f32x4){0.f, 0.f, 0.f, 0.f}, ay = ax;
#pragma unroll
    for (int kb = 0; kb < 2; ++kb) {
      ax = mfma16(*(const bf16x8*)(AT + q * 128 + kb * 64 + g * 16), sf[kb], ax);
      ay = mfma16(*(const bf16x8*)(RT + q * 128 + kb * 64 + g * 16), sf[kb], ay);
    }
    { u32x4 w; w.x = 0u; w.y = 0u; w.z = vv.x; w.w = vv.y; ax = mfma16(*(const bf16x8*)(MKA + q * 64 + g * 16), __builtin_bit_cast(bf16x8, w), ax); }
    const f32x4 au = mfma16(*(const bf16x8*)(TTI + q * 64 + g * 16), frag_lo(ax), (f32x4){0.f, 0.f, 0.f, 0.f});
    u32x4 uvw; uvw.x = pk2(au[0], au[1]); uvw.y = pk2(au[2], au[3]); uvw.z = vv.x; uvw.w = vv.y;
    const bf16x8 uvf = __builtin_bit_cast(bf16x8, uvw);
    ay = mfma16(*(const bf16x8*)(MBK + q * 64 + g * 16), uvf, ay);
#pragma unroll
    for (int jt = 0; jt < 4; ++jt) {
      const f32x4 gc4 = *(const f32x4*)(GC + 16 * jt + 4 * g);
      ST[jt] = mfma16(*(const bf16x8*)(BK + (16 * jt + q) * 64 + g * 16), uvf, ST[jt] * gc4);
    }
#pragma unroll
    for (int r = 0; r < 4; ++r) {
      const int tau = 4 * g + r, tok = tlo + ((e == 0) ? tau : (15 - tau));
      YS[(size_t)tok * 512] = (bf16_t)(pk2(ay[r], 0.f) & 0xffffu);
    }
  };
  issue_loads(0, 0); issue_loads(1, 1);
#pragma unroll 1
  for (int cp = 0; cp < S / 32; ++cp) {
    const int c0 = 2 * cp, c1 = 2 * cp + 1;
    stage1(c0, 0); stage1(c1, 1);
    __syncthreads();
    stage2(c0, 0); stage2(c1, 1);
    __syncthreads();
    if (c0 + 2 < S / 16) { issue_loads(c0 + 2, 0); issue_loads(c1 + 2, 1); }
    stage5(IMG0, 0); stage5(IMG0 + IMGB, 1);
    __syncthreads();
    stage6(c0, IMG0); stage6(c1, IMG0 + IMGB);
  }
  __syncthreads();
}

DEVI void ln_apply_rows_q(const Params& p, int l, int c, unsigned* qctr, char* lds) {
  int* s_itemp = (int*)(lds + LDS_CTRL + 16);
  for (;;) {
    __syncthreads();
    if (threadIdx.x == 0) *s_itemp = (int)__hip_atomic_fetch_add(qctr, 16u, __ATOMIC_RELAXED, __HIP_MEMORY_SCOPE_AGENT);
    __syncthreads();
    const int it0 = *s_itemp;
    if (it0 >= TC / 4) break;
    ln_apply_rows(p, l, c, it0, 1 << 30, it0 + 16);
  }
}

DEVI void signal_done(unsigned* c0, unsigned* c1, unsigned n) {
  asm volatile("s_waitcnt vmcnt(0)" ::: "memory");
  __syncthreads();
  if (threadIdx.x == 0 && n) {
    __builtin_amdgcn_fence(__ATOMIC_RELEASE, "agent");
    asm volatile("s_waitcnt vmcnt(0)" ::: "memory");
    __hip_atomic_fetch_add(c0, n, __ATOMIC_RELAXED, __HIP_MEMORY_SCOPE_AGENT);
    if (c1) __hip_atomic_fetch_add(c1, n, __ATOMIC_RELAXED, __HIP_MEMORY_SCOPE_AGENT);
  }
}
DEVI void wait_count(unsigned* ctr, unsigned target) {
  if (threadIdx.x == 0) {
    unsigned sp = 0;
    while (__hip_atomic_load(ctr, __ATOMIC_RELAXED, __HIP_MEMORY_SCOPE_AGENT) < target) { __builtin_amdgcn_s_sleep(2); if (++sp > (1u << 24)) break; }
    __builtin_amdgcn_fence(__ATOMIC_ACQUIRE, "agent");
    asm volatile("s_waitcnt vmcnt(0)" ::: "memory");
  }
  __syncthreads();
}
DEVI void b_panels(const Params& p, int l, int c, char* lds, bool fence) {
  LAUNDER_S(l); LAUNDER_S(c);
  unsigned* W = (unsigned*)(p.ws + WS_CTL) + 64 * (24 + 4 * (l * NCHUNK + c));
  unsigned nb = 0;
  for (int jb = blockIdx.x; jb < 14 * 64; jb += gridDim.x) { p_tile(p, l, c, jb & 63, 16 + (jb >> 6), lds); __syncthreads(); ++nb; }
  if (fence) { signal_done(W + 16, W + 32, nb); return; }
  if (threadIdx.x == 0 && nb) {
    __hip_atomic_fetch_add(W + 16, nb, __ATOMIC_RELAXED, __HIP_MEMORY_SCOPE_AGENT);
    __hip_atomic_fetch_add(W + 32, nb, __ATOMIC_RELAXED, __HIP_MEMORY_SCOPE_AGENT);
  }
}
DEVI void phase_pm(const Params& p, int l, int c, char* lds, bool pre_b = false) {
  LAUNDER_S(l); LAUNDER_S(c);
  unsigned* W = (unsigned*)(p.ws + WS_CTL) + 64 * (24 + 4 * (l * NCHUNK + c));
  unsigned* ctr = (unsigned*)(p.ws + WS_CTL) + 64 * (1 + l * NCHUNK + c);
  int* s_itemp = (int*)(lds + LDS_CTRL + 16);
  const int role = *(const int*)(lds + LDS_CTRL + 20);
  const int nextra = (l == 0 && c == 0) ? 128 : 0;
  constexpr int NB_T = 14 * 64, NN_T = 50 * 64;
  __syncthreads();
  if (threadIdx.x == 0) *s_itemp = (role == 0) ? (int)__hip_atomic_fetch_add(W + 48, 1u, __ATOMIC_RELAXED, __HIP_MEMORY_SCOPE_AGENT) : 64;
  __syncthreads();
  const int my_scan = *s_itemp;
  if (!pre_b) b_panels(p, l, c, lds, true);
  const bool has_ln = !(l == 0 && c == 0);
  const int pl = (c == 0) ? l - 1 : l, pc = (c == 0) ? NCHUNK - 1 : c - 1;
  unsigned* cu_busy = (unsigned*)(p.ws + WS_CTL) + 16384 + *(const int*)(lds + LDS_CTRL + 24);
  if (my_scan < 64) {
    wait_count(W + 16, NB_T);
    if (threadIdx.x == 0) __hip_atomic_store(cu_busy, 1u, __ATOMIC_RELAXED, __HIP_MEMORY_SCOPE_AGENT);
    __builtin_amdgcn_s_setprio(1);
    scan_item(p, l, c, my_scan, lds);
    __builtin_amdgcn_s_setprio(0);
    if (threadIdx.x == 0) __hip_atomic_store(cu_busy, 0u, __ATOMIC_RELAXED, __HIP_MEMORY_SCOPE_AGENT);
  }
  unsigned nd = 0;
  auto yield_to_scan = [&]() {
    __syncthreads();
    if (threadIdx.x == 0) *s_itemp = (int)__hip_atomic_load(cu_busy, __ATOMIC_RELAXED, __HIP_MEMORY_SCOPE_AGENT);
    __syncthreads();
    if (*s_itemp) {
      signal_done(W + 32, nullptr, nd); nd = 0;
      if (has_ln) ln_apply_rows_q(p, pl, pc, W + 8, lds);
      if (threadIdx.x == 0) { unsigned sp = 0; while (__hip_atomic_load(cu_busy, __ATOMIC_RELAXED, __HIP_MEMORY_SCOPE_AGENT) != 0u) { __builtin_amdgcn_s_sleep(16); if (++sp > (1u << 20)) break; } }
      __syncthreads();
    }
  };
  {
    unsigned* Q = (unsigned*)(p.ws + WS_CTL) + 12288 + 64 * 8 * (l * NCHUNK + c);
    const unsigned myx = ((unsigned)__builtin_amdgcn_s_getreg((3 << 11) | 20) & 0xFu) & 7u;
    const int per_q = 50 * 8;
    for (int k = 0; k < 8; ++k) {
      const unsigned x = (myx + (unsigned)k) & 7u;
      const int lim = per_q + ((x == 0u) ? nextra : 0);
      for (;;) {
        yield_to_scan();
        __syncthreads();
        if (threadIdx.x == 0) *s_itemp = (int)__hip_atomic_fetch_add(Q + 64 * x, 1u, __ATOMIC_RELAXED, __HIP_MEMORY_SCOPE_AGENT);
        __syncthreads();
        const int jn = *s_itemp;
        if (jn >= lim) break;
        if (jn < per_q) { const int npp = jn >> 3; p_tile(p, l, c, 8 * (jn & 7) + (int)x, npp < 16 ? npp : npp + 14, lds); }
        else memkv_tile(p, jn - per_q, lds);
        ++nd;
      }
    }
  }
  signal_done(W + 32, nullptr, nd);
  wait_count(W + 32, (unsigned)(NB_T + NN_T + nextra));
  constexpr int N_D = 512, N_C = 512, N_A = 1536, N_M = 256, N_ALL = N_D + N_C + N_A + N_M;
  for (;;) {
    __syncthreads();
    if (threadIdx.x == 0) *s_itemp = (int)atomicAdd(ctr, 1u);
    __syncthreads();
    int it = *s_itemp;
    if (it >= N_ALL) break;
    if (it < N_D) { attn_tile_D(p, l, c, it, lds, 0); continue; } it -= N_D;
    if (it < N_C) { attn_tile_CM(p, l, c, it, false, lds, 0); continue; } it -= N_C;
    if (it < N_A) { attn_tile_A(p, l, c, it, lds); continue; } it -= N_A;
    attn_tile_CM(p, l, c, it, true, lds, 0);
  }
  if (has_ln) ln_apply_rows_q(p, pl, pc, W + 8, lds);
  for (int i = 0; i < 8; ++i) { const int t = blockIdx.x + 512 * i; p_tile_probe<2>(p, l, c, t & 63, (t >> 6) & 63, lds); __syncthreads(); }
  for (;;) {
    __syncthreads();
    if (threadIdx.x == 0) *s_itemp = (int)__hip_atomic_fetch_add(W + 48, 1u, __ATOMIC_RELAXED, __HIP_MEMORY_SCOPE_AGENT);
    __syncthreads();
    const int t = *s_itemp;
    if (t >= 64) break;
    scan_item(p, l, c, t, lds);
  }
}

DEVI void phase_finalize(const Params& p, int l, int c, char* lds, int dry = 0) {
  unsigned char* ws = p.ws;
  LAUNDER_S(l); LAUNDER_S(c); LAUNDER_GP(ws);
  int tid_ = threadIdx.x; LAUNDER_V(tid_);
  bf16_t* P = (bf16_t*)(ws + WS_P);
  const int gt = blockIdx.x * 256 + tid_, GT = gridDim.x * 256;
  {
    const bf16_t* AT = (const bf16_t*)(ws + WS_AT); const float* LSE = (const float*)(ws + WS_LSE);
    for (int i = gt; i < TC * 64; i += GT) {
      const int tok = i >> 6, ch = i & 63, h = ch >> 3;
      const float l0 = LSE[(size_t)tok * 8 + h], l1 = LSE[(size_t)TC * 8 + (size_t)tok * 8 + h], l2 = LSE[(size_t)2 * TC * 8 + (size_t)tok * 8 + h];
      const float mx = fmaxf(l0, fmaxf(l1, l2));
      float w0 = exp2f(l0 - mx), w1 = exp2f(l1 - mx), w2 = exp2f(l2 - mx);
      const float inv = 1.f / (w0 + w1 + w2); w0 *= inv; w1 *= inv; w2 *= inv;
      const u32x4 o0 = *(const u32x4*)(AT + (size_t)tok * 512 + 8 * ch), o1 = *(const u32x4*)(AT + (size_t)TC * 512 + (size_t)tok * 512 + 8 * ch),
                  o2 = *(const u32x4*)(AT + (size_t)2 * TC * 512 + (size_t)tok * 512 + 8 * ch);
      bf16_t* gp = P + (size_t)tok * PC + A_G + 8 * ch;
      const u32x4 gg = *(const u32x4*)gp;
      u32x4 w;
#pragma unroll
      for (int k = 0; k < 4; ++k) {
        const float lo = (w0 * bflo(o0[k]) + w1 * bflo(o1[k]) + w2 * bflo(o2[k])) * silu_f(bflo(gg[k]));
        const float hi = (w0 * bfhi(o0[k]) + w1 * bfhi(o1[k]) + w2 * bfhi(o2[k])) * silu_f(bfhi(gg[k]));
        w[k] = pk2(lo, hi);
      }
      if (!dry) *(u32x4*)gp = w;
    }
  }
  {
    const bf16_t* YS = (const bf16_t*)(ws + WS_YS); const float* BONP = (const float*)(ws + WS_BONP);
    const float* mu = p.in[6] + (size_t)l * 2 * 1792;
    const float* lng = p.in[14] + (size_t)l * 512; const float* lnb = p.in[15] + (size_t)l * 512;
    for (int i = gt; i < TC * 64; i += GT) {
      const int tok = i >> 6, ch = i & 63, h = ch >> 3, t = tok & (S - 1);
      const u32x4 yf = *(const u32x4*)(YS + (size_t)tok * 512 + 8 * ch), yb = *(const u32x4*)(YS + (size_t)TC * 512 + (size_t)tok * 512 + 8 * ch);
      float y[8]; float s = 0.f;
#pragma unroll
      for (int k = 0; k < 4; ++k) { y[2 * k] = bflo(yf[k]) + bflo(yb[k]); y[2 * k + 1] = bfhi(yf[k]) + bfhi(yb[k]); s += y[2 * k] + y[2 * k + 1]; }
      s += __shfl_xor(s, 1); s += __shfl_xor(s, 2); s += __shfl_xor(s, 4);
      const float mean = s * (1.f / 64.f); float s2 = 0.f;
#pragma unroll
      for (int k = 0; k < 8; ++k) { y[k] -= mean; s2 += y[k] * y[k]; }
      s2 += __shfl_xor(s2, 1); s2 += __shfl_xor(s2, 2); s2 += __shfl_xor(s2, 4);
      const float rstd = rsqrtf(s2 * (1.f / 64.f) + 64e-5f);
      const f32x4 bp0 = *(const f32x4*)(BONP + ((size_t)tok * 8 + h) * 4), bp1 = *(const f32x4*)(BONP + (size_t)TC * 32 + ((size_t)tok * 8 + h) * 4);
      const float bon = ((bp0[0] + bp0[1]) + (bp0[2] + bp0[3])) + ((bp1[0] + bp1[1]) + (bp1[2] + bp1[3]));
      const bf16_t* vp = P + (size_t)tok * PC + B_V + 8 * ch;
      const u32x4 v0 = *(const u32x4*)vp;
      const u32x4 vm = (t > 0) ? *(const u32x4*)(vp - PC) : (u32x4){0u, 0u, 0u, 0u};
      const u32x4 vq = (t < S - 1) ? *(const u32x4*)(vp + PC) : (u32x4){0u, 0u, 0u, 0u};
      bf16_t* gp = P + (size_t)tok * PC + B_G + 8 * ch;
      const u32x4 gg = *(const u32x4*)gp;
      u32x4 w;
#pragma unroll
      for (int k = 0; k < 4; ++k) {
        float res[2];
#pragma unroll
        for (int hh = 0; hh < 2; ++hh) {
          const int col = 8 * ch + 2 * k + hh;
          const float x0 = hh ? bfhi(v0[k]) : bflo(v0[k]), xm = hh ? bfhi(vm[k]) : bflo(vm[k]), xp = hh ? bfhi(vq[k]) : bflo(vq[k]);
          const float vs = x0 + mu[1024 + col] * (xm - x0) + mu[1792 + 1024 + col] * (xp - x0);
          const float gn = y[2 * k + hh] * rstd * lng[col] + lnb[col];
          const float gv = hh ? bfhi(gg[k]) : bflo(gg[k]);
          res[hh] = (gn + bon * vs) * silu_f(gv);
        }
        w[k] = pk2(res[0], res[1]);
      }
      if (!dry) *(u32x4*)gp = w;
    }
  }
}

DEVI void phase_ygemm(const Params& p, int l, int c, char* lds) {
  unsigned char* ws = p.ws;
  LAUNDER_S(l); LAUNDER_S(c); LAUNDER_GP(ws);
  int tid_ = threadIdx.x; LAUNDER_V(tid_);
  const int lane = tid_ & 63, wave = tid_ >> 6, wm = wave >> 1, wn = wave & 1, q = lane & 15, g = lane >> 4;
  const bf16_t* HB = (const bf16_t*)(ws + WS_HB) + (size_t)c * TC * DM;
  const bf16_t* P = (const bf16_t*)(ws + WS_P);
  const bf16_t* WG = (const bf16_t*)(ws + WS_WGATE);
  const bf16_t* WB = (const bf16_t*)(ws + WS_WBR);
  bf16_t* Y = (bf16_t*)(ws + WS_AT);
  const float* bg = p.in[23] + (size_t)l * 5120;
  for (int it = blockIdx.x; it < 512; it += gridDim.x) {
    const int xcd = it & 7, loc = it >> 3;
    const int np = xcd, mp = loc;
    const int m0 = mp * 128, n0 = np * 128;
    f32x4 y[4][4]; zero_acc(y);
#pragma unroll 1
    for (int br = 0; br < 5; ++br) {
      const int gcol = br == 0 ? A_G : br == 1 ? B_G : br == 2 ? C_G : br == 3 ? D_G : M_G;
      const int kw = br == 4 ? 256 : 512;
      f32x4 acc[4][4]; zero_acc(acc);
      gemm_core<true>(P + (size_t)m0 * PC + gcol, PC, WB + (size_t)n0 * 2304 + 512 * br, 2304, kw / 64, acc, lds);
      unsigned pp[4][4][2];
#pragma unroll
      for (int j = 0; j < 4; ++j)
#pragma unroll
        for (int i = 0; i < 4; ++i) { pp[j][i][0] = pk2(acc[j][i][0], acc[j][i][1]); pp[j][i][1] = pk2(acc[j][i][2], acc[j][i][3]); }
      zero_acc(acc);
      gemm_core<true>(HB + (size_t)m0 * DM, DM, WG + (size_t)(br * 1024 + n0) * DM, DM, 16, acc, lds);
#pragma unroll
      for (int j = 0; j < 4; ++j) {
        const f32x4 bv = *(const f32x4*)(bg + br * 1024 + n0 + wn * 64 + 16 * j + 4 * g);
#pragma unroll
        for (int i = 0; i < 4; ++i) {
          y[j][i][0] += sigmoid_f(acc[j][i][0] + bv[0]) * bflo(pp[j][i][0]);
          y[j][i][1] += sigmoid_f(acc[j][i][1] + bv[1]) * bfhi(pp[j][i][0]);
          y[j][i][2] += sigmoid_f(acc[j][i][2] + bv[2]) * bflo(pp[j][i][1]);
          y[j][i][3] += sigmoid_f(acc[j][i][3] + bv[3]) * bfhi(pp[j][i][1]);
        }
      }
    }
#pragma unroll
    for (int i = 0; i < 4; ++i) {
      bf16_t* rowp = Y + (size_t)(m0 + wm * 64 + 16 * i + q) * DM + n0 + wn * 64 + 4 * g;
#pragma unroll
      for (int j = 0; j < 4; ++j) { u32x2 w; w.x = pk2(y[j][i][0], y[j][i][1]); w.y = pk2(y[j][i][2], y[j][i][3]); *(u32x2*)(rowp + 16 * j) = w; }
    }
  }
}

DEVI void phase_outgemm(const Params& p, int l, int c, char* lds) {
  unsigned char* ws = p.ws;
  LAUNDER_S(l); LAUNDER_S(c); LAUNDER_GP(ws);
  int tid = threadIdx.x; LAUNDER_V(tid);
  const int lane = tid & 63, wave = tid >> 6, wm = wave >> 1, wn = wave & 1, q = lane & 15, g = lane >> 4;
  const bf16_t* Y = (const bf16_t*)(ws + WS_AT);
  const bf16_t* WO = (const bf16_t*)(ws + WS_WOUT) + (size_t)l * 1024 * 1024;
  float* H = p.out + (size_t)c * TC * DM;
  f32x2* ST = (f32x2*)(ws + WS_STATS) + (size_t)c * TC * 16;
  const float alpha = 1.41421356237309515f;
  for (int it = blockIdx.x; it < 512; it += gridDim.x) {
    const int np = it & 7, mp = it >> 3;
    const int m0 = mp * 128, n0 = np * 128;
    f32x4 acc[4][4]; zero_acc(acc);
    gemm_core(Y + (size_t)m0 * DM, DM, WO + (size_t)n0 * DM, DM, 16, acc, lds);
#pragma unroll
    for (int i = 0; i < 4; ++i) {
      const int row = m0 + wm * 64 + 16 * i + q;
      float* hp = H + (size_t)row * DM + n0 + wn * 64 + 4 * g;
      float s = 0.f;
#pragma unroll
      for (int j = 0; j < 4; ++j) { const f32x4 hv = *(const f32x4*)(hp + 16 * j); acc[j][i] = acc[j][i] + alpha * hv; s += (acc[j][i][0] + acc[j][i][1]) + (acc[j][i][2] + acc[j][i][3]); }
      s += __shfl_xor(s, 16); s += __shfl_xor(s, 32);
      const float mw = s * (1.f / 64.f);
      float m2 = 0.f;
#pragma unroll
      for (int j = 0; j < 4; ++j) { const f32x4 d = acc[j][i] - mw; m2 += (d[0] * d[0] + d[1] * d[1]) + (d[2] * d[2] + d[3] * d[3]); *(f32x4*)(hp + 16 * j) = acc[j][i]; }
      m2 += __shfl_xor(m2, 16); m2 += __shfl_xor(m2, 32);
      if (g == 0) ST[(size_t)row * 16 + np * 2 + wn] = (f32x2){mw, m2};
    }
  }
}

DEVI void ln_apply_rows(const Params& p, int l, int c, int first, int stride, int last) {
  unsigned char* ws = p.ws;
  l = __builtin_amdgcn_readfirstlane(l); c = __builtin_amdgcn_readfirstlane(c);
  LAUNDER_S(l); LAUNDER_S(c); LAUNDER_GP(ws);
  int tid = threadIdx.x; LAUNDER_V(tid);
  const int lane = tid & 63, wave = tid >> 6;
  float* H = p.out + (size_t)c * TC * DM;
  bf16_t* HB = (bf16_t*)(ws + WS_HB) + (size_t)c * TC * DM;
  const f32x2* ST = (const f32x2*)(ws + WS_STATS) + (size_t)c * TC * 16;
  const float* lg = p.in[25] + (size_t)l * DM; const float* lb = p.in[26] + (size_t)l * DM;
  for (int it = first; it < last && it < TC / 4; it += stride == (1 << 30) ? 1 : stride) {
    const int row = it * 4 + wave;
    const f32x2 st = ST[(size_t)row * 16 + (lane & 15)];
    float ms = st.x;
    ms += __shfl_xor(ms, 1); ms += __shfl_xor(ms, 2); ms += __shfl_xor(ms, 4); ms += __shfl_xor(ms, 8);
    const float mean = ms * (1.f / 16.f);
    const float dm = st.x - mean;
    float m2 = st.y + 64.f * dm * dm;
    m2 += __shfl_xor(m2, 1); m2 += __shfl_xor(m2, 2); m2 += __shfl_xor(m2, 4); m2 += __shfl_xor(m2, 8);
    const float rstd = rsqrtf(m2 * (1.f / DM) + 1e-5f);
    f32x4* hp = (f32x4*)(H + (size_t)row * DM);
    u32x2* hbp = (u32x2*)(HB + (size_t)row * DM);
#pragma unroll
    for (int j = 0; j < 4; ++j) {
      const f32x4 x = hp[lane + 64 * j];
      const f32x4 gv = ((const f32x4*)lg)[lane + 64 * j], bv = ((const f32x4*)lb)[lane + 64 * j];
      const f32x4 o = (x - mean) * rstd * gv + bv;
      hp[lane + 64 * j] = o;
      u32x2 w; w.x = pk2(o[0], o[1]); w.y = pk2(o[2], o[3]);
      hbp[lane + 64 * j] = w;
    }
  }
}

#define XB_TMO      128
#define XB_XCNT(j)  (256  + 64 * (j))
#define XB_XSUB(j)  (1280 + 64 * (j))
#define XB_XGEN(j)  (2304 + 64 * (j))
#define XB_TOP      3328
#define XB_TOPGEN   3392
#define XCD_BAR_WORDS 3456
#define XB_SPIN_CAP (1u << 22)
#define LAS __attribute__((address_space(3)))
DEVI unsigned xb_ld(unsigned* p) { return __hip_atomic_load(p, __ATOMIC_RELAXED, __HIP_MEMORY_SCOPE_AGENT); }
DEVI unsigned xb_add(unsigned* p, unsigned v) { return __hip_atomic_fetch_add(p, v, __ATOMIC_RELAXED, __HIP_MEMORY_SCOPE_AGENT); }
DEVI unsigned xb_xcc_id() { return (unsigned)__builtin_amdgcn_s_getreg((3 << 11) | 20) & 0xFu; }
#define XB_SPIN(cond, bar) do { unsigned _sp = 0; while (cond) { __builtin_amdgcn_s_sleep(1); \
    if ((++_sp & 255u) == 0u) { if (xb_ld(&(bar)[XB_TMO])) break; if (_sp > XB_SPIN_CAP) { atomicAdd(&(bar)[XB_TMO], 1u); break; } } } } while (0)
struct XcdBarrier { unsigned* bar; unsigned x; volatile LAS unsigned* st; };
DEVI XcdBarrier xcd_barrier_post(unsigned* bar, volatile LAS unsigned* st) {
  XcdBarrier b; b.bar = bar; b.x = xb_xcc_id(); b.st = st;
  if (threadIdx.x == 0) (void)xb_add(&bar[XB_XCNT(b.x)], 1u);
  return b;
}
DEVI void xcd_barrier_complete(unsigned* bar, unsigned x, unsigned& nloc, unsigned& nx) {
  const unsigned G = gridDim.x * gridDim.y * gridDim.z;
  unsigned sum, cnt, mine, sp = 0u;
  for (;;) {
    sum = 0u; cnt = 0u; mine = 0u;
#pragma unroll
    for (unsigned j = 0; j < 16; ++j) { const unsigned c = xb_ld(&bar[XB_XCNT(j)]); sum += c; cnt += (c > 0u) ? 1u : 0u; mine = (j == x) ? c : mine; }
    if (sum == G) break;
    __builtin_amdgcn_s_sleep(1);
    if ((++sp & 255u) == 0u) { if (xb_ld(&bar[XB_TMO])) break; if (sp > XB_SPIN_CAP) { atomicAdd(&bar[XB_TMO], 1u); break; } }
  }
  nloc = mine > 0u ? mine : 1u; nx = cnt > 0u ? cnt : 1u;
}
DEVI void xcd_barrier1(const XcdBarrier& b) {
  asm volatile("s_waitcnt vmcnt(0)" ::: "memory");
  __syncthreads();
  if (threadIdx.x == 0) {
    unsigned* bar = b.bar;
    __builtin_amdgcn_s_waitcnt(0);
    unsigned nloc = b.st[0], nx = b.st[1];
    if (nloc == 0u) { xcd_barrier_complete(bar, b.x, nloc, nx); b.st[0] = nloc; b.st[1] = nx; }
    const unsigned old = xb_add(&bar[XB_XSUB(b.x)], 1u);
    const unsigned gen = old / nloc;
    if (old + 1u == (gen + 1u) * nloc) {
      __builtin_amdgcn_fence(__ATOMIC_RELEASE, "agent");
      asm volatile("s_waitcnt vmcnt(0)" ::: "memory");
      const unsigned og = xb_add(&bar[XB_TOP], 1u);
      const unsigned tg = og / nx;
      if (og + 1u == (tg + 1u) * nx) xb_add(&bar[XB_TOPGEN], 1u);
      else XB_SPIN(xb_ld(&bar[XB_TOPGEN]) == tg, bar);
      __builtin_amdgcn_fence(__ATOMIC_ACQUIRE, "agent");
      xb_add(&bar[XB_XGEN(b.x)], 1u);
      asm volatile("s_waitcnt vmcnt(0)" ::: "memory");
    } else {
      XB_SPIN(xb_ld(&bar[XB_XGEN(b.x)]) == gen, bar);
      __builtin_amdgcn_fence(__ATOMIC_ACQUIRE, "agent");
      asm volatile("s_waitcnt vmcnt(0)" ::: "memory");
    }
  }
  __syncthreads();
}

DEVI void xcd_barrier(const XcdBarrier& b) {
  xcd_barrier1(b);
#if DUP_PHASE == 9
  xcd_barrier1(b);
#endif
}

constexpr int LDS_BYTES = LDS_BYTES_C;

#if !MEGA
template <int PH>
__global__ void __launch_bounds__(256, 2) k_phase(Params p, int l, int c) {
  __shared__ __attribute__((aligned(16))) char lds[LDS_BYTES];
  if (PH == 0) phase_setup(p, lds);
  if (PH == 1) phase_pm(p, l, c, lds);
  if (PH == 3) phase_finalize(p, l, c, lds);
  if (PH == 4) phase_ygemm(p, l, c, lds);
  if (PH == 5) phase_outgemm(p, l, c, lds);
  if (PH == 6) convert_layer_weights(p, l, blockIdx.x, gridDim.x, (float*)lds);
}
#endif

__global__ void __launch_bounds__(256, 2) k_mega(Params p) {
  __shared__ __attribute__((aligned(16))) char lds[LDS_BYTES];
  cg::grid_group grid = cg::this_grid();
  volatile LAS unsigned* st = (volatile LAS unsigned*)(lds + LDS_CTRL);
  if (threadIdx.x == 0) { st[0] = 0u; st[1] = 0u; }
  __syncthreads();
  XcdBarrier bar = xcd_barrier_post((unsigned*)(p.ws + WS_CTL) + 4096, st);
  if (threadIdx.x == 0) {
    const unsigned hw = (unsigned)__builtin_amdgcn_s_getreg((31 << 11) | 4);
    const unsigned key = (bar.x << 8) | ((hw >> 8) & 0xffu);
    const unsigned slot = atomicAdd((unsigned*)(p.ws + WS_CTL) + 8192 + key, 1u);
    *(volatile int*)(lds + LDS_CTRL + 20) = (int)(slot & 1u);
    *(volatile int*)(lds + LDS_CTRL + 24) = (int)key;
  }
  __syncthreads();
  phase_setup(p, lds);
#if DUP_PHASE == 10
  xcd_barrier(bar);
  phase_setup(p, lds);
#endif
  xcd_barrier(bar);
  if (p.out == nullptr) grid.sync();
#pragma unroll 1
  for (int l = 0; l < 2; ++l) {
#pragma unroll 1
    for (int c = 0; c < NCHUNK; ++c) {
      phase_pm(p, l, c, lds, !(l == 0 && c == 0));
      xcd_barrier(bar);
#if DUP_PHASE == 3
      { int dry = 1; LAUNDER_S(dry); phase_finalize(p, l, c, lds, dry); xcd_barrier(bar); }
#endif
      phase_finalize(p, l, c, lds);
      xcd_barrier(bar);
      {
        constexpr int NREP4 = (DUP_PHASE == 4) ? 2 : 1;
#pragma unroll 1
        for (int rep = 0; rep < NREP4; ++rep) {
          phase_ygemm(p, l, c, lds);
          if (rep == NREP4 - 1) {
            if (c + 1 < NCHUNK) b_panels(p, l, c + 1, lds, false);
            else if (l == 0) convert_layer_weights(p, 1, blockIdx.x, gridDim.x, (float*)lds, 16 * 128);
          }
          xcd_barrier(bar);
        }
      }
      phase_outgemm(p, l, c, lds);
      if (l == 0 && c == NCHUNK - 1) {
        convert_layer_weights(p, 1, 16 * 128 + (int)blockIdx.x, gridDim.x, (float*)lds);
        b_panels(p, 1, 0, lds, false);
      }
      xcd_barrier(bar);
    }
  }
  ln_apply_rows(p, 1, NCHUNK - 1, (int)blockIdx.x, (int)gridDim.x);
}

extern "C" void kernel_launch(void* const* d_in, const int* in_sizes, int n_in, void* d_out, int out_size, void* d_ws, size_t ws_size, hipStream_t stream) {
  Params p{};
  for (int i = 0; i < 27; ++i) p.in[i] = (const float*)d_in[i];
  p.out = (float*)d_out; p.ws = (unsigned char*)d_ws;
  (void)hipMemsetAsync((char*)d_ws + WS_CTL, 0, 131072, stream);
#if MEGA
  static int grid_blocks = 0;
  if (!grid_blocks) {
    int dev = 0, cus = 0, per_cu = 0;
    (void)hipGetDevice(&dev);
    (void)hipDeviceGetAttribute(&cus, hipDeviceAttributeMultiprocessorCount, dev);
    (void)hipOccupancyMaxActiveBlocksPerMultiprocessor(&per_cu, k_mega, 256, 0);
    if (per_cu > 2) per_cu = 2;
    if (per_cu < 1) per_cu = 1;
    grid_blocks = cus * per_cu;
  }
  void* args[] = {&p};
  hipError_t e = hipLaunchCooperativeKernel((void*)k_mega, dim3(grid_blocks), dim3(256), args, 0, stream);
  if (e != hipSuccess) fprintf(stderr, "cooperative launch failed: %s (grid %d)\n", hipGetErrorString(e), grid_blocks);
#else
  const int G = 512;
  hipLaunchKernelGGL(k_phase<0>, dim3(G), dim3(256), 0, stream, p, 0, 0);
  for (int l = 0; l < 2; ++l) {
    if (l == 1) hipLaunchKernelGGL(k_phase<6>, dim3(G), dim3(256), 0, stream, p, 1, 0);
    for (int c = 0; c < NCHUNK; ++c) {
      hipLaunchKernelGGL(k_phase<1>, dim3(G), dim3(256), 0, stream, p, l, c);
      hipLaunchKernelGGL(k_phase<2>, dim3(G), dim3(256), 0, stream, p, l, c);
      hipLaunchKernelGGL(k_phase<3>, dim3(G), dim3(256), 0, stream, p, l, c);
      hipLaunchKernelGGL(k_phase<4>, dim3(G), dim3(256), 0, stream, p, l, c);
      hipLaunchKernelGGL(k_phase<5>, dim3(G), dim3(256), 0, stream, p, l, c);
    }
  }
#endif
}
```

Measured before the change: 3.468 ms.

## Rework weight conversion prefetch, RWKV exp math, scheduling and barrier signaling

Software-pipelines the fp32-to-bf16 weight transpose tiles and the setup layernorm rows so the next tile's global loads are issued before the current one is stored. RWKV decay and sigmoid now use a closed-form exp2 formulation, and finalize loops process two items at a time to overlap loads. The B-panel precompute that used to overlap the ygemm/outgemm phases is moved back into phase_pm, which now signals completion through per-XCD aggregated counters. The ygemm tile mapping and gemm_core template flag also change, and the cross-XCD barrier drops one generation counter. The intent is to hide load latency and cut atomic traffic, at the cost of losing the earlier cross-phase overlap of B panels and weight conversion.

```diff
diff --git a/kernel.hip b/kernel.hip
--- a/kernel.hip
+++ b/kernel.hip
@@ -12,6 +12,7 @@
 #endif
 
 #define DEVI __device__ __forceinline__
+#define LAS __attribute__((address_space(3)))
 typedef unsigned short bf16_t;
 typedef short bf16x8 __attribute__((ext_vector_type(8)));
 typedef float f32x4 __attribute__((ext_vector_type(4)));
@@ -116,19 +117,58 @@
   __syncthreads();
 }
 
+struct TcDesc { const float* src; bf16_t* dst; int N, ldd, k0, n0; };
+DEVI TcDesc tc_desc(const Params& p, int l, int it) {
+  constexpr int T_IN = 16 * 128, T_G = 16 * 80, T_B = 36 * 16;
+  TcDesc d; int r = it;
+  if (r < T_IN) { d.src = p.in[5] + (size_t)l * 1024 * 8192; d.dst = (bf16_t*)(p.ws + WS_WIN); d.N = 8192; d.ldd = 1024; }
+  else if ((r -= T_IN) < T_G) { d.src = p.in[22] + (size_t)l * 1024 * 5120; d.dst = (bf16_t*)(p.ws + WS_WGATE); d.N = 5120; d.ldd = 1024; }
+  else if ((r -= T_G) < T_B) { d.src = p.in[21] + (size_t)l * 2304 * 1024; d.dst = (bf16_t*)(p.ws + WS_WBR); d.N = 1024; d.ldd = 2304; }
+  else { r -= T_B; d.src = p.in[24] + (size_t)l * 1024 * 1024; d.dst = (bf16_t*)(p.ws + WS_WOUT) + (size_t)l * 1024 * 1024; d.N = 1024; d.ldd = 1024; }
+  const int ntn = d.N >> 6, tk = r / ntn;
+  d.k0 = tk * 64; d.n0 = (r - tk * ntn) * 64;
+  return d;
+}
+DEVI void tc_load(const TcDesc& d, float (&v)[16]) {
+  int tid = threadIdx.x; LAUNDER_V(tid);
+  const int cx = tid & 63, ry = tid >> 6;
+#pragma unroll
+  for (int i = 0; i < 16; ++i) v[i] = d.src[(size_t)(d.k0 + 4 * i + ry) * d.N + d.n0 + cx];
+}
+DEVI void tc_store(const TcDesc& d, const float (&v)[16], float* lds) {
+  int tid = threadIdx.x; LAUNDER_V(tid);
+  {
+    const int cx = tid & 63, ry = tid >> 6;
+#pragma unroll
+    for (int i = 0; i < 16; ++i) lds[(4 * i + ry) * 65 + cx] = v[i];
+  }
+  __syncthreads();
+  {
+    const int kx = tid & 7, ny = tid >> 3;
+#pragma unroll
+    for (int i = 0; i < 2; ++i) {
+      const int n = ny + 32 * i; const float* sp = lds + (8 * kx) * 65 + n;
+      u32x4 o; o.x = pk2(sp[0], sp[65]); o.y = pk2(sp[130], sp[195]); o.z = pk2(sp[260], sp[325]); o.w = pk2(sp[390], sp[455]);
+      *(u32x4*)(d.dst + (size_t)(d.n0 + n) * d.ldd + d.k0 + 8 * kx) = o;
+    }
+  }
+  __syncthreads();
+}
 DEVI void convert_layer_weights(const Params& p, int l, int first, int stride, float* lds, int last = 16 * 128 + 16 * 80 + 36 * 16 + 16 * 16) {
-  unsigned char* ws = p.ws;
-  const float* w_in = p.in[5] + (size_t)l * 1024 * 8192;
-  const float* w_gate = p.in[22] + (size_t)l * 1024 * 5120;
-  const float* w_br = p.in[21] + (size_t)l * 2304 * 1024;
-  const float* w_out = p.in[24] + (size_t)l * 1024 * 1024;
-  constexpr int T_IN = 16 * 128, T_G = 16 * 80, T_B = 36 * 16, T_O = 16 * 16;
+  if (first >= last) return;
+  TcDesc d = tc_desc(p, l, first);
+  float v[16];
+  tc_load(d, v);
   for (int it = first; it < last; it += stride) {
-    int r = it;
-    if (r < T_IN) { tconv_tile(w_in, 1024, 8192, (bf16_t*)(ws + WS_WIN), 1024, r, lds); continue; } r -= T_IN;
-    if (r < T_G) { tconv_tile(w_gate, 1024, 5120, (bf16_t*)(ws + WS_WGATE), 1024, r, lds); continue; } r -= T_G;
-    if (r < T_B) { tconv_tile(w_br, 2304, 1024, (bf16_t*)(ws + WS_WBR), 2304, r, lds); continue; } r -= T_B;
-    tconv_tile(w_out, 1024, 1024, (bf16_t*)(ws + WS_WOUT) + (size_t)l * 1024 * 1024, 1024, r, lds);
+    const int nx = it + stride;
+    TcDesc dn = d; float vn[16];
+    if (nx < last) { dn = tc_desc(p, l, nx); tc_load(dn, vn); }
+    tc_store(d, v, lds);
+    if (nx < last) {
+      d = dn;
+#pragma unroll
+      for (int i = 0; i < 16; ++i) v[i] = vn[i];
+    }
   }
 }
 
@@ -146,11 +186,24 @@
   {
     const float* x = p.in[0]; const float* g = p.in[2]; const float* b = p.in[3];
     bf16_t* hb = (bf16_t*)(ws + WS_HB);
-    for (int row = bid * 4 + wave; row < T_ALL; row += G * 4) {
+    int row = bid * 4 + wave;
+    f32x4 v[4];
+    if (row < T_ALL) {
       const f32x4* xr = (const f32x4*)(x + (size_t)row * DM) + lane;
-      f32x4 v[4]; float s = 0.f;
-#pragma unroll
-      for (int j = 0; j < 4; ++j) { v[j] = xr[64 * j]; s += (v[j].x + v[j].y) + (v[j].z + v[j].w); }
+#pragma unroll
+      for (int j = 0; j < 4; ++j) v[j] = xr[64 * j];
+    }
+    for (; row < T_ALL; row += G * 4) {
+      const int nrow = row + G * 4;
+      f32x4 vn[4];
+      if (nrow < T_ALL) {
+        const f32x4* xr = (const f32x4*)(x + (size_t)nrow * DM) + lane;
+#pragma unroll
+        for (int j = 0; j < 4; ++j) vn[j] = xr[64 * j];
+      }
+      float s = 0.f;
+#pragma unroll
+      for (int j = 0; j < 4; ++j) s += (v[j].x + v[j].y) + (v[j].z + v[j].w);
       const float mean = wave_sum(s) * (1.f / DM); float s2 = 0.f;
 #pragma unroll
       for (int j = 0; j < 4; ++j) { v[j] = v[j] - mean; s2 += (v[j].x * v[j].x + v[j].y * v[j].y) + (v[j].z * v[j].z + v[j].w * v[j].w); }
@@ -162,6 +215,10 @@
         ((f32x4*)(p.out + (size_t)row * DM))[lane + 64 * j] = o;
         u32x2 w; w.x = pk2(o.x, o.y); w.y = pk2(o.z, o.w);
         ((u32x2*)(hb + (size_t)row * DM))[lane + 64 * j] = w;
+      }
+      if (nrow < T_ALL) {
+#pragma unroll
+        for (int j = 0; j < 4; ++j) v[j] = vn[j];
       }
     }
   }
@@ -309,67 +366,6 @@
   }
 }
 
-template <int MODE>
-DEVI void gemm_core_probe(const bf16_t* __restrict__ Ag, int lda, const bf16_t* __restrict__ Bg, int ldb, int nk, f32x4 (&acc)[4][4], char* lds) {
-  int tid = threadIdx.x;
-  asm volatile("" : "+v"(tid));
-  const int lane = tid & 63, wave = tid >> 6, wm = wave >> 1, wn = wave & 1;
-  char* As = lds; char* Bs = lds + 32768;
-  const int srow = 8 * wave + (lane >> 3), sch = (lane & 7) ^ (lane >> 3);
-  const bf16_t* ap = Ag + (size_t)srow * lda + sch * 8;
-  const bf16_t* bp = Bg + (size_t)srow * ldb + sch * 8;
-#pragma unroll
-  for (int i = 0; i < 4; ++i) {
-    __builtin_amdgcn_global_load_lds((const unsigned*)(ap + (size_t)(32 * i) * lda), (unsigned*)(As + (4 * i + wave) * 1024), 16, 0, 0);
-    __builtin_amdgcn_global_load_lds((const unsigned*)(bp + (size_t)(32 * i) * ldb), (unsigned*)(Bs + (4 * i + wave) * 1024), 16, 0, 0);
-  }
-  asm volatile("s_waitcnt vmcnt(0)" ::: "memory");
-  __syncthreads();
-  const int frow = (lane & 15) * 128, fg = lane >> 4, fx = lane & 7;
-  for (int kt = 0; kt < nk; ++kt) {
-    const int cur = kt & 1;
-    if (kt + 1 < nk && MODE != 1) {
-      ap += 64; bp += 64;
-      char* Aw = As + (cur ^ 1) * 16384; char* Bw = Bs + (cur ^ 1) * 16384;
-#pragma unroll
-      for (int i = 0; i < 4; ++i) {
-        __builtin_amdgcn_global_load_lds((const unsigned*)(ap + (size_t)(32 * i) * lda), (unsigned*)(Aw + (4 * i + wave) * 1024), 16, 0, 0);
-        __builtin_amdgcn_global_load_lds((const unsigned*)(bp + (size_t)(32 * i) * ldb), (unsigned*)(Bw + (4 * i + wave) * 1024), 16, 0, 0);
-      }
-    }
-    const char* Ab = As + cur * 16384 + wm * 8192 + frow;
-    const char* Bb = Bs + cur * 16384 + wn * 8192 + frow;
-#pragma unroll
-    for (int ks = 0; ks < (MODE == 2 ? 0 : 2); ++ks) {
-      const int co = ((4 * ks + fg) ^ fx) << 4;
-      bf16x8 af[4], bf[4];
-#pragma unroll
-      for (int i = 0; i < 4; ++i) { af[i] = *(const bf16x8*)(Ab + i * 2048 + co); bf[i] = *(const bf16x8*)(Bb + i * 2048 + co); }
-#pragma unroll
-      for (int j = 0; j < 4; ++j)
-#pragma unroll
-        for (int i = 0; i < 4; ++i) acc[j][i] = mfma16(bf[j], af[i], acc[j][i]);
-
-    }
-    asm volatile("s_waitcnt vmcnt(0)" ::: "memory");
-    __syncthreads();
-  }
-}
-
-
-template <int MODE>
-DEVI void p_tile_probe(const Params& p, int l, int c, int mp, int np, char* lds) {
-  unsigned char* ws = p.ws;
-  LAUNDER_GP(ws);
-  const bf16_t* HB = (const bf16_t*)(ws + WS_HB) + (size_t)c * TC * DM;
-  const bf16_t* WIN = (const bf16_t*)(ws + WS_WIN);
-  f32x4 acc[4][4]; zero_acc(acc);
-  gemm_core_probe<MODE>(HB + (size_t)(mp * 128) * DM, DM, WIN + (size_t)(np * 128) * DM, DM, 16, acc, lds);
-#pragma unroll
-  for (int j = 0; j < 4; ++j)
-#pragma unroll
-    for (int i = 0; i < 4; ++i) asm volatile("" :: "v"(acc[j][i]));
-}
 DEVI void ln_apply_rows(const struct Params& p, int l, int c, int first, int stride, int last = TC / 4);
 DEVI void p_tile(const Params& p, int l, int c, int mp, int np, char* lds) {
   unsigned char* ws = p.ws;
@@ -815,8 +811,9 @@
   for (int i = tid; i < 512; i += 256) { char* ib = IMG0 + (i >> 8) * IMGB; ((unsigned*)(ib + 12288))[i & 255] = 0u; ((unsigned*)(ib + 14336))[i & 255] = 0u; }
   const f32x4 k_k = *(const f32x4*)(p.in[11] + (size_t)l * 512 + 64 * h + 4 * cg);
   const int cl = 16 * wave + q;
-  const float w0c = p.in[7][(size_t)l * 1024 + e * 512 + 64 * h + cl];
-  const float a0c = p.in[9][(size_t)l * 1024 + e * 512 + 64 * h + cl];
+  constexpr float LOG2E = 1.44269504088896341f;
+  const float w0c2 = -LOG2E * p.in[7][(size_t)l * 1024 + e * 512 + 64 * h + cl];
+  const float a0c2 = -LOG2E * p.in[9][(size_t)l * 1024 + e * 512 + 64 * h + cl];
   const float k_ac = p.in[12][(size_t)l * 512 + 64 * h + cl];
   const float r_kc = p.in[13][(size_t)l * 512 + 64 * h + cl];
   bf16x8 wuf[2], auf[2];
@@ -919,10 +916,8 @@
     for (int r = 0; r < 4; ++r) {
       const int tau = 4 * g + r;
       const float rr = bf1(XR[tau * 64 + cl]), kx = bf1(XK[tau * 64 + cl]), kkx = bf1(XKK[tau * 64 + cl]);
-      const float xw = -(w0c + aw[r]);
-      const float sp = fmaxf(xw, 0.f) + __logf(1.f + __expf(-fabsf(xw)));
-      lw[r] = -__expf(-sp - 0.5f);
-      const float asg = rcp_f(1.f + __expf(-(a0c + aa[r])));
+      lw[r] = (-0.60653065971263342f * LOG2E) * rcp_f(1.f + __builtin_amdgcn_exp2f(__builtin_fmaf(aw[r], -LOG2E, w0c2)));
+      const float asg = rcp_f(1.f + __builtin_amdgcn_exp2f(__builtin_fmaf(aa[r], -LOG2E, a0c2)));
       const float ke = kx * (1.f + (asg - 1.f) * k_ac);
       av[r] = -kkx; bv[r] = kkx * asg; kv[r] = ke; rv[r] = rr;
       bo[r] = rr * ke * r_kc;
@@ -932,13 +927,13 @@
     { float x = __shfl_up(t2, 16); if (lane >= 16) t2 += x; x = __shfl_up(t2, 32); if (lane >= 32) t2 += x; }
     const float offs = t2 - G[3];
     const float Ga = __shfl(t2, q + 48);
-    const float gC = __expf(Ga);
+    const float gC = __builtin_amdgcn_exp2f(Ga);
     float bh[4], kh[4];
 #pragma unroll
     for (int r = 0; r < 4; ++r) {
       const int tau = 4 * g + r;
       const float Gr = G[r] + offs;
-      const float eG = __expf(Gr), eGm1 = __expf(Gr - lw[r]), enG = __expf(-Gr), eGC = gC * enG;
+      const float eG = __builtin_amdgcn_exp2f(Gr), eGm1 = __builtin_amdgcn_exp2f(Gr - lw[r]), enG = __builtin_amdgcn_exp2f(-Gr), eGC = gC * enG;
       *(bf16_t*)(AT + tau * 128 + pB * 2) = (bf16_t)(pk2(av[r] * eGm1, 0.f) & 0xffffu);
       *(bf16_t*)(RT + tau * 128 + pB * 2) = (bf16_t)(pk2(rv[r] * eG, 0.f) & 0xffffu);
       *(bf16_t*)(BT + tau * 128 + pB * 2) = (bf16_t)(pk2(bv[r] * enG, 0.f) & 0xffffu);
@@ -1034,7 +1029,7 @@
 }
 
 DEVI void ln_apply_rows_q(const Params& p, int l, int c, unsigned* qctr, char* lds) {
-  int* s_itemp = (int*)(lds + LDS_CTRL + 16);
+  volatile LAS int* s_itemp = (volatile LAS int*)(lds + LDS_CTRL + 16);
   for (;;) {
     __syncthreads();
     if (threadIdx.x == 0) *s_itemp = (int)__hip_atomic_fetch_add(qctr, 16u, __ATOMIC_RELAXED, __HIP_MEMORY_SCOPE_AGENT);
@@ -1055,6 +1050,47 @@
     if (c1) __hip_atomic_fetch_add(c1, n, __ATOMIC_RELAXED, __HIP_MEMORY_SCOPE_AGENT);
   }
 }
+DEVI void signal_done_xcd(unsigned* xw, unsigned nloc, unsigned* c0, unsigned* c1, unsigned n) {
+  asm volatile("s_waitcnt vmcnt(0)" ::: "memory");
+  __syncthreads();
+  if (threadIdx.x == 0) {
+    const unsigned old = __hip_atomic_fetch_add(xw, (n << 16) | 1u, __ATOMIC_RELAXED, __HIP_MEMORY_SCOPE_AGENT);
+    if ((old & 0xffffu) + 1u == nloc) {
+      const unsigned tot = (old >> 16) + n;
+      __builtin_amdgcn_fence(__ATOMIC_RELEASE, "agent");
+      asm volatile("s_waitcnt vmcnt(0)" ::: "memory");
+      __hip_atomic_fetch_add(c0, tot, __ATOMIC_RELAXED, __HIP_MEMORY_SCOPE_AGENT);
+      if (c1) __hip_atomic_fetch_add(c1, tot, __ATOMIC_RELAXED, __HIP_MEMORY_SCOPE_AGENT);
+    }
+  }
+}
+DEVI void count_done(unsigned* c0, unsigned n, unsigned* c1 = nullptr) {
+  asm volatile("s_waitcnt vmcnt(0)" ::: "memory");
+  __syncthreads();
+  if (threadIdx.x == 0 && n) {
+    __hip_atomic_fetch_add(c0, n, __ATOMIC_RELAXED, __HIP_MEMORY_SCOPE_AGENT);
+    if (c1) __hip_atomic_fetch_add(c1, n, __ATOMIC_RELAXED, __HIP_MEMORY_SCOPE_AGENT);
+  }
+}
+DEVI void wait_count_flush(unsigned* ctr, unsigned target, unsigned* fl, unsigned nx) {
+  if (threadIdx.x == 0) {
+    unsigned sp = 0;
+    while (__hip_atomic_load(ctr, __ATOMIC_RELAXED, __HIP_MEMORY_SCOPE_AGENT) < target) { __builtin_amdgcn_s_sleep(2); if (++sp > (1u << 24)) break; }
+    if (__hip_atomic_load(fl + 16, __ATOMIC_RELAXED, __HIP_MEMORY_SCOPE_AGENT) < nx) {
+      const unsigned xq = ((unsigned)__builtin_amdgcn_s_getreg((3 << 11) | 20) & 0xFu) & 7u;
+      if (__hip_atomic_exchange(fl + xq, 1u, __ATOMIC_RELAXED, __HIP_MEMORY_SCOPE_AGENT) == 0u) {
+        __builtin_amdgcn_fence(__ATOMIC_RELEASE, "agent");
+        asm volatile("s_waitcnt vmcnt(0)" ::: "memory");
+        __hip_atomic_fetch_add(fl + 16, 1u, __ATOMIC_RELAXED, __HIP_MEMORY_SCOPE_AGENT);
+      }
+      sp = 0;
+      while (__hip_atomic_load(fl + 16, __ATOMIC_RELAXED, __HIP_MEMORY_SCOPE_AGENT) < nx) { __builtin_amdgcn_s_sleep(2); if (++sp > (1u << 24)) break; }
+    }
+    __builtin_amdgcn_fence(__ATOMIC_ACQUIRE, "agent");
+    asm volatile("s_waitcnt vmcnt(0)" ::: "memory");
+  }
+  __syncthreads();
+}
 DEVI void wait_count(unsigned* ctr, unsigned target) {
   if (threadIdx.x == 0) {
     unsigned sp = 0;
@@ -1064,33 +1100,30 @@
   }
   __syncthreads();
 }
-DEVI void b_panels(const Params& p, int l, int c, char* lds, bool fence) {
-  LAUNDER_S(l); LAUNDER_S(c);
-  unsigned* W = (unsigned*)(p.ws + WS_CTL) + 64 * (24 + 4 * (l * NCHUNK + c));
-  unsigned nb = 0;
-  for (int jb = blockIdx.x; jb < 14 * 64; jb += gridDim.x) { p_tile(p, l, c, jb & 63, 16 + (jb >> 6), lds); __syncthreads(); ++nb; }
-  if (fence) { signal_done(W + 16, W + 32, nb); return; }
-  if (threadIdx.x == 0 && nb) {
-    __hip_atomic_fetch_add(W + 16, nb, __ATOMIC_RELAXED, __HIP_MEMORY_SCOPE_AGENT);
-    __hip_atomic_fetch_add(W + 32, nb, __ATOMIC_RELAXED, __HIP_MEMORY_SCOPE_AGENT);
-  }
-}
-DEVI void phase_pm(const Params& p, int l, int c, char* lds, bool pre_b = false) {
+DEVI void phase_pm(const Params& p, int l, int c, char* lds) {
   LAUNDER_S(l); LAUNDER_S(c);
   unsigned* W = (unsigned*)(p.ws + WS_CTL) + 64 * (24 + 4 * (l * NCHUNK + c));
   unsigned* ctr = (unsigned*)(p.ws + WS_CTL) + 64 * (1 + l * NCHUNK + c);
-  int* s_itemp = (int*)(lds + LDS_CTRL + 16);
-  const int role = *(const int*)(lds + LDS_CTRL + 20);
+  volatile LAS int* s_itemp = (volatile LAS int*)(lds + LDS_CTRL + 16);
+  const int role = *(const volatile LAS int*)(lds + LDS_CTRL + 20);
   const int nextra = (l == 0 && c == 0) ? 128 : 0;
   constexpr int NB_T = 14 * 64, NN_T = 50 * 64;
   __syncthreads();
   if (threadIdx.x == 0) *s_itemp = (role == 0) ? (int)__hip_atomic_fetch_add(W + 48, 1u, __ATOMIC_RELAXED, __HIP_MEMORY_SCOPE_AGENT) : 64;
   __syncthreads();
   const int my_scan = *s_itemp;
-  if (!pre_b) b_panels(p, l, c, lds, true);
+  {
+    unsigned nb = 0;
+    for (int jb = blockIdx.x; jb < NB_T; jb += gridDim.x) { p_tile(p, l, c, jb & 63, 16 + (jb >> 6), lds); __syncthreads(); ++nb; }
+    {
+      const unsigned xq = ((unsigned)__builtin_amdgcn_s_getreg((3 << 11) | 20) & 0xFu) & 7u;
+      const unsigned nloc_ = (unsigned)__builtin_amdgcn_readfirstlane((int)*(volatile LAS unsigned*)(lds + LDS_CTRL));
+      signal_done_xcd((unsigned*)(p.ws + WS_CTL) + 7680 + 64 * (l * NCHUNK + c) + 2 * xq, nloc_, W + 16, W + 32, nb);
+    }
+  }
   const bool has_ln = !(l == 0 && c == 0);
   const int pl = (c == 0) ? l - 1 : l, pc = (c == 0) ? NCHUNK - 1 : c - 1;
-  unsigned* cu_busy = (unsigned*)(p.ws + WS_CTL) + 16384 + *(const int*)(lds + LDS_CTRL + 24);
+  unsigned* cu_busy = (unsigned*)(p.ws + WS_CTL) + 16384 + *(const volatile LAS int*)(lds + LDS_CTRL + 24);
   if (my_scan < 64) {
     wait_count(W + 16, NB_T);
     if (threadIdx.x == 0) __hip_atomic_store(cu_busy, 1u, __ATOMIC_RELAXED, __HIP_MEMORY_SCOPE_AGENT);
@@ -1099,13 +1132,14 @@
     __builtin_amdgcn_s_setprio(0);
     if (threadIdx.x == 0) __hip_atomic_store(cu_busy, 0u, __ATOMIC_RELAXED, __HIP_MEMORY_SCOPE_AGENT);
   }
-  unsigned nd = 0;
+  unsigned nd = 0, ndd = 0;
   auto yield_to_scan = [&]() {
     __syncthreads();
     if (threadIdx.x == 0) *s_itemp = (int)__hip_atomic_load(cu_busy, __ATOMIC_RELAXED, __HIP_MEMORY_SCOPE_AGENT);
     __syncthreads();
     if (*s_itemp) {
-      signal_done(W + 32, nullptr, nd); nd = 0;
+      count_done(W + 40, ndd, W + 32); ndd = 0;
+      count_done(W + 32, nd); nd = 0;
       if (has_ln) ln_apply_rows_q(p, pl, pc, W + 8, lds);
       if (threadIdx.x == 0) { unsigned sp = 0; while (__hip_atomic_load(cu_busy, __ATOMIC_RELAXED, __HIP_MEMORY_SCOPE_AGENT) != 0u) { __builtin_amdgcn_s_sleep(16); if (++sp > (1u << 20)) break; } }
       __syncthreads();
@@ -1125,14 +1159,22 @@
         __syncthreads();
         const int jn = *s_itemp;
         if (jn >= lim) break;
-        if (jn < per_q) { const int npp = jn >> 3; p_tile(p, l, c, 8 * (jn & 7) + (int)x, npp < 16 ? npp : npp + 14, lds); }
-        else memkv_tile(p, jn - per_q, lds);
-        ++nd;
-      }
-    }
-  }
-  signal_done(W + 32, nullptr, nd);
-  wait_count(W + 32, (unsigned)(NB_T + NN_T + nextra));
+        const int pidx = jn >> 3;
+        const bool isD = jn < per_q && pidx < 16;
+        if (!isD && ndd) { count_done(W + 40, ndd, W + 32); ndd = 0; }
+        if (jn < per_q) {
+          const int npp = pidx < 16 ? 44 + pidx : pidx < 26 ? 18 + pidx : pidx < 42 ? pidx - 26 : pidx < 46 ? pidx - 12 : 14 + pidx;
+          p_tile(p, l, c, 8 * (jn & 7) + (int)x, npp, lds);
+        } else memkv_tile(p, jn - per_q, lds);
+        if (isD) ++ndd; else ++nd;
+      }
+    }
+  }
+  count_done(W + 40, ndd, W + 32);
+  count_done(W + 32, nd);
+  const unsigned nx_ = (unsigned)__builtin_amdgcn_readfirstlane((int)*(volatile LAS unsigned*)(lds + LDS_CTRL + 4));
+  wait_count_flush(W + 40, 16u * 64u, (unsigned*)(p.ws + WS_CTL) + 7680 + 64 * (l * NCHUNK + c) + 40, nx_);
+  bool all_p = false;
   constexpr int N_D = 512, N_C = 512, N_A = 1536, N_M = 256, N_ALL = N_D + N_C + N_A + N_M;
   for (;;) {
     __syncthreads();
@@ -1140,13 +1182,13 @@
     __syncthreads();
     int it = *s_itemp;
     if (it >= N_ALL) break;
+    if (it >= N_D && !all_p) { wait_count_flush(W + 32, (unsigned)(NB_T + NN_T + nextra), (unsigned*)(p.ws + WS_CTL) + 7680 + 64 * (l * NCHUNK + c) + 16, nx_); all_p = true; }
     if (it < N_D) { attn_tile_D(p, l, c, it, lds, 0); continue; } it -= N_D;
     if (it < N_C) { attn_tile_CM(p, l, c, it, false, lds, 0); continue; } it -= N_C;
-    if (it < N_A) { attn_tile_A(p, l, c, it, lds); continue; } it -= N_A;
-    attn_tile_CM(p, l, c, it, true, lds, 0);
+    if (it < N_M) { attn_tile_CM(p, l, c, it, true, lds, 0); continue; } it -= N_M;
+    attn_tile_A(p, l, c, it, lds);
   }
   if (has_ln) ln_apply_rows_q(p, pl, pc, W + 8, lds);
-  for (int i = 0; i < 8; ++i) { const int t = blockIdx.x + 512 * i; p_tile_probe<2>(p, l, c, t & 63, (t >> 6) & 63, lds); __syncthreads(); }
   for (;;) {
     __syncthreads();
     if (threadIdx.x == 0) *s_itemp = (int)__hip_atomic_fetch_add(W + 48, 1u, __ATOMIC_RELAXED, __HIP_MEMORY_SCOPE_AGENT);
@@ -1165,50 +1207,62 @@
   const int gt = blockIdx.x * 256 + tid_, GT = gridDim.x * 256;
   {
     const bf16_t* AT = (const bf16_t*)(ws + WS_AT); const float* LSE = (const float*)(ws + WS_LSE);
-    for (int i = gt; i < TC * 64; i += GT) {
+    struct LA { float l0, l1, l2; u32x4 o0, o1, o2, gg; };
+    auto loadA = [&](int i, LA& r) {
       const int tok = i >> 6, ch = i & 63, h = ch >> 3;
-      const float l0 = LSE[(size_t)tok * 8 + h], l1 = LSE[(size_t)TC * 8 + (size_t)tok * 8 + h], l2 = LSE[(size_t)2 * TC * 8 + (size_t)tok * 8 + h];
-      const float mx = fmaxf(l0, fmaxf(l1, l2));
-      float w0 = exp2f(l0 - mx), w1 = exp2f(l1 - mx), w2 = exp2f(l2 - mx);
+      r.l0 = LSE[(size_t)tok * 8 + h]; r.l1 = LSE[(size_t)TC * 8 + (size_t)tok * 8 + h]; r.l2 = LSE[(size_t)2 * TC * 8 + (size_t)tok * 8 + h];
+      r.o0 = *(const u32x4*)(AT + (size_t)tok * 512 + 8 * ch); r.o1 = *(const u32x4*)(AT + (size_t)TC * 512 + (size_t)tok * 512 + 8 * ch);
+      r.o2 = *(const u32x4*)(AT + (size_t)2 * TC * 512 + (size_t)tok * 512 + 8 * ch);
+      r.gg = *(const u32x4*)(P + (size_t)tok * PC + A_G + 8 * ch);
+    };
+    auto doA = [&](int i, const LA& r) {
+      const int tok = i >> 6, ch = i & 63;
+      const float mx = fmaxf(r.l0, fmaxf(r.l1, r.l2));
+      float w0 = exp2f(r.l0 - mx), w1 = exp2f(r.l1 - mx), w2 = exp2f(r.l2 - mx);
       const float inv = 1.f / (w0 + w1 + w2); w0 *= inv; w1 *= inv; w2 *= inv;
-      const u32x4 o0 = *(const u32x4*)(AT + (size_t)tok * 512 + 8 * ch), o1 = *(const u32x4*)(AT + (size_t)TC * 512 + (size_t)tok * 512 + 8 * ch),
-                  o2 = *(const u32x4*)(AT + (size_t)2 * TC * 512 + (size_t)tok * 512 + 8 * ch);
-      bf16_t* gp = P + (size_t)tok * PC + A_G + 8 * ch;
-      const u32x4 gg = *(const u32x4*)gp;
       u32x4 w;
 #pragma unroll
       for (int k = 0; k < 4; ++k) {
-        const float lo = (w0 * bflo(o0[k]) + w1 * bflo(o1[k]) + w2 * bflo(o2[k])) * silu_f(bflo(gg[k]));
-        const float hi = (w0 * bfhi(o0[k]) + w1 * bfhi(o1[k]) + w2 * bfhi(o2[k])) * silu_f(bfhi(gg[k]));
+        const float lo = (w0 * bflo(r.o0[k]) + w1 * bflo(r.o1[k]) + w2 * bflo(r.o2[k])) * silu_f(bflo(r.gg[k]));
+        const float hi = (w0 * bfhi(r.o0[k]) + w1 * bfhi(r.o1[k]) + w2 * bfhi(r.o2[k])) * silu_f(bfhi(r.gg[k]));
         w[k] = pk2(lo, hi);
       }
-      if (!dry) *(u32x4*)gp = w;
+      if (!dry) *(u32x4*)(P + (size_t)tok * PC + A_G + 8 * ch) = w;
+    };
+    for (int i = gt; i < TC * 64; i += 2 * GT) {
+      const int i2 = i + GT; const bool two = i2 < TC * 64;
+      LA ra, rb;
+      loadA(i, ra); if (two) loadA(i2, rb);
+      doA(i, ra); if (two) doA(i2, rb);
     }
   }
   {
     const bf16_t* YS = (const bf16_t*)(ws + WS_YS); const float* BONP = (const float*)(ws + WS_BONP);
     const float* mu = p.in[6] + (size_t)l * 2 * 1792;
     const float* lng = p.in[14] + (size_t)l * 512; const float* lnb = p.in[15] + (size_t)l * 512;
-    for (int i = gt; i < TC * 64; i += GT) {
+    struct LB { u32x4 yf, yb, v0, vm, vq, gg; f32x4 bp0, bp1; };
+    auto loadB = [&](int i, LB& r) {
       const int tok = i >> 6, ch = i & 63, h = ch >> 3, t = tok & (S - 1);
-      const u32x4 yf = *(const u32x4*)(YS + (size_t)tok * 512 + 8 * ch), yb = *(const u32x4*)(YS + (size_t)TC * 512 + (size_t)tok * 512 + 8 * ch);
+      r.yf = *(const u32x4*)(YS + (size_t)tok * 512 + 8 * ch); r.yb = *(const u32x4*)(YS + (size_t)TC * 512 + (size_t)tok * 512 + 8 * ch);
+      r.bp0 = *(const f32x4*)(BONP + ((size_t)tok * 8 + h) * 4); r.bp1 = *(const f32x4*)(BONP + (size_t)TC * 32 + ((size_t)tok * 8 + h) * 4);
+      const bf16_t* vp = P + (size_t)tok * PC + B_V + 8 * ch;
+      r.v0 = *(const u32x4*)vp;
+      r.vm = (t > 0) ? *(const u32x4*)(vp - PC) : (u32x4){0u, 0u, 0u, 0u};
+      r.vq = (t < S - 1) ? *(const u32x4*)(vp + PC) : (u32x4){0u, 0u, 0u, 0u};
+      r.gg = *(const u32x4*)(P + (size_t)tok * PC + B_G + 8 * ch);
+    };
+    auto doB = [&](int i, const LB& r) {
+      const int tok = i >> 6, ch = i & 63;
       float y[8]; float s = 0.f;
 #pragma unroll
-      for (int k = 0; k < 4; ++k) { y[2 * k] = bflo(yf[k]) + bflo(yb[k]); y[2 * k + 1] = bfhi(yf[k]) + bfhi(yb[k]); s += y[2 * k] + y[2 * k + 1]; }
+      for (int k = 0; k < 4; ++k) { y[2 * k] = bflo(r.yf[k]) + bflo(r.yb[k]); y[2 * k + 1] = bfhi(r.yf[k]) + bfhi(r.yb[k]); s += y[2 * k] + y[2 * k + 1]; }
       s += __shfl_xor(s, 1); s += __shfl_xor(s, 2); s += __shfl_xor(s, 4);
       const float mean = s * (1.f / 64.f); float s2 = 0.f;
 #pragma unroll
       for (int k = 0; k < 8; ++k) { y[k] -= mean; s2 += y[k] * y[k]; }
       s2 += __shfl_xor(s2, 1); s2 += __shfl_xor(s2, 2); s2 += __shfl_xor(s2, 4);
       const float rstd = rsqrtf(s2 * (1.f / 64.f) + 64e-5f);
-      const f32x4 bp0 = *(const f32x4*)(BONP + ((size_t)tok * 8 + h) * 4), bp1 = *(const f32x4*)(BONP + (size_t)TC * 32 + ((size_t)tok * 8 + h) * 4);
-      const float bon = ((bp0[0] + bp0[1]) + (bp0[2] + bp0[3])) + ((bp1[0] + bp1[1]) + (bp1[2] + bp1[3]));
-      const bf16_t* vp = P + (size_t)tok * PC + B_V + 8 * ch;
-      const u32x4 v0 = *(const u32x4*)vp;
-      const u32x4 vm = (t > 0) ? *(const u32x4*)(vp - PC) : (u32x4){0u, 0u, 0u, 0u};
-      const u32x4 vq = (t < S - 1) ? *(const u32x4*)(vp + PC) : (u32x4){0u, 0u, 0u, 0u};
-      bf16_t* gp = P + (size_t)tok * PC + B_G + 8 * ch;
-      const u32x4 gg = *(const u32x4*)gp;
+      const float bon = ((r.bp0[0] + r.bp0[1]) + (r.bp0[2] + r.bp0[3])) + ((r.bp1[0] + r.bp1[1]) + (r.bp1[2] + r.bp1[3]));
       u32x4 w;
 #pragma unroll
       for (int k = 0; k < 4; ++k) {
@@ -1216,15 +1270,21 @@
 #pragma unroll
         for (int hh = 0; hh < 2; ++hh) {
           const int col = 8 * ch + 2 * k + hh;
-          const float x0 = hh ? bfhi(v0[k]) : bflo(v0[k]), xm = hh ? bfhi(vm[k]) : bflo(vm[k]), xp = hh ? bfhi(vq[k]) : bflo(vq[k]);
+          const float x0 = hh ? bfhi(r.v0[k]) : bflo(r.v0[k]), xm = hh ? bfhi(r.vm[k]) : bflo(r.vm[k]), xp = hh ? bfhi(r.vq[k]) : bflo(r.vq[k]);
           const float vs = x0 + mu[1024 + col] * (xm - x0) + mu[1792 + 1024 + col] * (xp - x0);
           const float gn = y[2 * k + hh] * rstd * lng[col] + lnb[col];
-          const float gv = hh ? bfhi(gg[k]) : bflo(gg[k]);
+          const float gv = hh ? bfhi(r.gg[k]) : bflo(r.gg[k]);
           res[hh] = (gn + bon * vs) * silu_f(gv);
         }
         w[k] = pk2(res[0], res[1]);
       }
-      if (!dry) *(u32x4*)gp = w;
+      if (!dry) *(u32x4*)(P + (size_t)tok * PC + B_G + 8 * ch) = w;
+    };
+    for (int i = gt; i < TC * 64; i += 2 * GT) {
+      const int i2 = i + GT; const bool two = i2 < TC * 64;
+      LB ra, rb;
+      loadB(i, ra); if (two) loadB(i2, rb);
+      doB(i, ra); if (two) doB(i2, rb);
     }
   }
 }
@@ -1242,7 +1302,7 @@
   const float* bg = p.in[23] + (size_t)l * 5120;
   for (int it = blockIdx.x; it < 512; it += gridDim.x) {
     const int xcd = it & 7, loc = it >> 3;
-    const int np = xcd, mp = loc;
+    const int np = loc & 7, mp = 8 * (loc >> 3) + xcd;
     const int m0 = mp * 128, n0 = np * 128;
     f32x4 y[4][4]; zero_acc(y);
 #pragma unroll 1
@@ -1257,7 +1317,7 @@
 #pragma unroll
         for (int i = 0; i < 4; ++i) { pp[j][i][0] = pk2(acc[j][i][0], acc[j][i][1]); pp[j][i][1] = pk2(acc[j][i][2], acc[j][i][3]); }
       zero_acc(acc);
-      gemm_core<true>(HB + (size_t)m0 * DM, DM, WG + (size_t)(br * 1024 + n0) * DM, DM, 16, acc, lds);
+      gemm_core<false>(HB + (size_t)m0 * DM, DM, WG + (size_t)(br * 1024 + n0) * DM, DM, 16, acc, lds);
 #pragma unroll
       for (int j = 0; j < 4; ++j) {
         const f32x4 bv = *(const f32x4*)(bg + br * 1024 + n0 + wn * 64 + 16 * j + 4 * g);
@@ -1354,7 +1414,6 @@
 #define XB_TOPGEN   3392
 #define XCD_BAR_WORDS 3456
 #define XB_SPIN_CAP (1u << 22)
-#define LAS __attribute__((address_space(3)))
 DEVI unsigned xb_ld(unsigned* p) { return __hip_atomic_load(p, __ATOMIC_RELAXED, __HIP_MEMORY_SCOPE_AGENT); }
 DEVI unsigned xb_add(unsigned* p, unsigned v) { return __hip_atomic_fetch_add(p, v, __ATOMIC_RELAXED, __HIP_MEMORY_SCOPE_AGENT); }
 DEVI unsigned xb_xcc_id() { return (unsigned)__builtin_amdgcn_s_getreg((3 << 11) | 20) & 0xFu; }
@@ -1394,10 +1453,9 @@
       asm volatile("s_waitcnt vmcnt(0)" ::: "memory");
       const unsigned og = xb_add(&bar[XB_TOP], 1u);
       const unsigned tg = og / nx;
-      if (og + 1u == (tg + 1u) * nx) xb_add(&bar[XB_TOPGEN], 1u);
-      else XB_SPIN(xb_ld(&bar[XB_TOPGEN]) == tg, bar);
+      if (og + 1u != (tg + 1u) * nx) XB_SPIN(xb_ld(&bar[XB_TOP]) < (tg + 1u) * nx, bar);
+      xb_add(&bar[XB_XGEN(b.x)], 1u);
       __builtin_amdgcn_fence(__ATOMIC_ACQUIRE, "agent");
-      xb_add(&bar[XB_XGEN(b.x)], 1u);
       asm volatile("s_waitcnt vmcnt(0)" ::: "memory");
     } else {
       XB_SPIN(xb_ld(&bar[XB_XGEN(b.x)]) == gen, bar);
@@ -1441,8 +1499,8 @@
     const unsigned hw = (unsigned)__builtin_amdgcn_s_getreg((31 << 11) | 4);
     const unsigned key = (bar.x << 8) | ((hw >> 8) & 0xffu);
     const unsigned slot = atomicAdd((unsigned*)(p.ws + WS_CTL) + 8192 + key, 1u);
-    *(volatile int*)(lds + LDS_CTRL + 20) = (int)(slot & 1u);
-    *(volatile int*)(lds + LDS_CTRL + 24) = (int)key;
+    *(volatile LAS int*)(lds + LDS_CTRL + 20) = (int)(slot & 1u);
+    *(volatile LAS int*)(lds + LDS_CTRL + 24) = (int)key;
   }
   __syncthreads();
   phase_setup(p, lds);
@@ -1456,7 +1514,7 @@
   for (int l = 0; l < 2; ++l) {
 #pragma unroll 1
     for (int c = 0; c < NCHUNK; ++c) {
-      phase_pm(p, l, c, lds, !(l == 0 && c == 0));
+      phase_pm(p, l, c, lds);
       xcd_barrier(bar);
 #if DUP_PHASE == 3
       { int dry = 1; LAUNDER_S(dry); phase_finalize(p, l, c, lds, dry); xcd_barrier(bar); }
@@ -1466,20 +1524,10 @@
       {
         constexpr int NREP4 = (DUP_PHASE == 4) ? 2 : 1;
 #pragma unroll 1
-        for (int rep = 0; rep < NREP4; ++rep) {
-          phase_ygemm(p, l, c, lds);
-          if (rep == NREP4 - 1) {
-            if (c + 1 < NCHUNK) b_panels(p, l, c + 1, lds, false);
-            else if (l == 0) convert_layer_weights(p, 1, blockIdx.x, gridDim.x, (float*)lds, 16 * 128);
-          }
-          xcd_barrier(bar);
-        }
+        for (int rep = 0; rep < NREP4; ++rep) { phase_ygemm(p, l, c, lds); xcd_barrier(bar); }
       }
       phase_outgemm(p, l, c, lds);
-      if (l == 0 && c == NCHUNK - 1) {
-        convert_layer_weights(p, 1, 16 * 128 + (int)blockIdx.x, gridDim.x, (float*)lds);
-        b_panels(p, 1, 0, lds, false);
-      }
+      if (l == 0 && c == NCHUNK - 1) convert_layer_weights(p, 1, blockIdx.x, gridDim.x, (float*)lds);
       xcd_barrier(bar);
     }
   }
```

Measured after the change: 2.928 ms (median of 3 runs). -15.6%, faster.
